# Performance work log

Measured on AMD Instinct MI355X. Metric: run time of the kernel, lower is better.

Reference implementation:

```python
"""Hybrid streaming-encoder trunk: DEPTH layers of a Griffin-style parallel-branch mixer
(chunked relative-bias attention + chunked gMLP spatial gating) followed by a SwiGLU FFN,
with pre-RMSNorm, plain residual adds and a final RMSNorm.

Inputs : x (BATCH, SEQ, D_MODEL) float32 plus per-layer parameters stacked on a leading DEPTH axis.
Output : (BATCH, SEQ, D_MODEL).
"""
import jax, jax.numpy as jnp
from jax import lax
import numpy as np

D_MODEL = 1024
BATCH = 4
SEQ = 4096
DEPTH = 2

CHUNK = 64
LEFT_CHUNKS = 8
BAND = (LEFT_CHUNKS + 1) * CHUNK
ATT_HEADS = 8
ATT_HEAD_DIM = 64
ATT_WIDTH = ATT_HEADS * ATT_HEAD_DIM
MAX_REL_DIST = 128
SGU_CHUNK = 128
SGU_GROUPS = 4
SGU_WIDTH = 512
SGU_GROUP_DIM = SGU_WIDTH // SGU_GROUPS
N_BRANCHES = 2
IN_WIDTH = 3 * ATT_WIDTH + 2 * SGU_WIDTH + N_BRANCHES * D_MODEL
D_FF = -(-(8 * D_MODEL) // (3 * 256)) * 256
EPS = 1e-6


def rmsnorm(x, g):
    xf = x.astype(jnp.float32)
    xf = xf * lax.rsqrt(jnp.mean(xf * xf, axis=-1, keepdims=True) + EPS)
    return (xf * g.astype(jnp.float32)).astype(x.dtype)


def layernorm(x, g, b):
    xf = x.astype(jnp.float32)
    mu = jnp.mean(xf, axis=-1, keepdims=True)
    var = jnp.mean(jnp.square(xf - mu), axis=-1, keepdims=True)
    y = (xf - mu) * lax.rsqrt(var + EPS) * g.astype(jnp.float32) + b.astype(jnp.float32)
    return y.astype(x.dtype)


def chunked_rel_attention(q, k, v, rel_bias):
    """q,k,v: (B, S, H, Dh); rel_bias: (H, 2*MAX_REL_DIST+1). Each chunk attends to its own
    chunk and the LEFT_CHUNKS previous chunks via a gathered key band. Returns (B, S, H*Dh)."""
    B, S, H, Dh = q.shape
    nc = S // CHUNK
    pad = LEFT_CHUNKS * CHUNK
    qc = q.reshape(B, nc, CHUNK, H, Dh)
    kp = jnp.pad(k, ((0, 0), (pad, 0), (0, 0), (0, 0)))
    vp = jnp.pad(v, ((0, 0), (pad, 0), (0, 0), (0, 0)))
    band_idx = jnp.arange(nc)[:, None] * CHUNK + jnp.arange(BAND)[None, :]
    kb = kp[:, band_idx]
    vb = vp[:, band_idx]
    scores = jnp.einsum('bcqhd,bckhd->bhcqk', qc, kb).astype(jnp.float32) * (Dh ** -0.5)
    q_pos = pad + jnp.arange(CHUNK)
    k_pos = jnp.arange(BAND)
    rel = jnp.clip(q_pos[:, None] - k_pos[None, :], -MAX_REL_DIST, MAX_REL_DIST) + MAX_REL_DIST
    bias = rel_bias.astype(jnp.float32)[:, rel]
    scores = scores + bias[None, :, None, :, :]
    key_chunk = jnp.arange(nc)[:, None] - LEFT_CHUNKS + (k_pos // CHUNK)[None, :]
    valid = key_chunk >= 0
    scores = jnp.where(valid[None, None, :, None, :], scores, jnp.float32(-1e30))
    probs = jax.nn.softmax(scores, axis=-1).astype(v.dtype)
    out = jnp.einsum('bhcqk,bckhd->bcqhd', probs, vb)
    return out.reshape(B, S, H * Dh)


def spatial_gating(u, v, ln_g, ln_b, w_s, b_s):
    """gMLP spatial gating over chunks of SGU_CHUNK positions: u * (W_s LN(v) + b), with W_s a
    lower-triangular (diagonal included) position-mixing matrix per channel group.
    u, v: (B, S, SGU_WIDTH); w_s: (G, T, T) [to, from]; b_s: (G, T)."""
    B, S, _ = v.shape
    ng = S // SGU_CHUNK
    v = layernorm(v, ln_g, ln_b)
    vg = v.reshape(B, ng, SGU_CHUNK, SGU_GROUPS, SGU_GROUP_DIM)
    causal = jnp.tril(jnp.ones((SGU_CHUNK, SGU_CHUNK), dtype=bool))
    w = jnp.where(causal[None], w_s, jnp.zeros_like(w_s))
    mixed = jnp.einsum('gts,bnsgd->bntgd', w, vg) + b_s.T[None, None, :, :, None]
    return u * mixed.reshape(B, S, SGU_WIDTH)


def setup_inputs(seed: int = 0) -> dict:
    key = jax.random.key(seed)
    ks = jax.random.split(key, 16)
    f32 = jnp.float32

    def nrm(k, shape, scale):
        return jax.random.normal(k, shape, f32) * scale

    x = nrm(ks[0], (BATCH, SEQ, D_MODEL), 1.0)
    norm_mix = 1.0 + nrm(ks[1], (DEPTH, D_MODEL), 0.02)
    w_in = nrm(ks[2], (DEPTH, D_MODEL, IN_WIDTH), D_MODEL ** -0.5)
    att_rel_bias = nrm(ks[3], (DEPTH, ATT_HEADS, 2 * MAX_REL_DIST + 1), 0.1)
    sgu_norm_gain = 1.0 + nrm(ks[4], (DEPTH, SGU_WIDTH), 0.02)
    sgu_norm_bias = nrm(ks[5], (DEPTH, SGU_WIDTH), 0.02)
    sgu_w = nrm(ks[6], (DEPTH, SGU_GROUPS, SGU_CHUNK, SGU_CHUNK), 0.5 * SGU_CHUNK ** -0.5)
    sgu_b = 1.0 + nrm(ks[7], (DEPTH, SGU_GROUPS, SGU_CHUNK), 0.02)
    w_br_att = nrm(ks[8], (DEPTH, ATT_WIDTH, D_MODEL), ATT_WIDTH ** -0.5)
    w_br_sgu = nrm(ks[9], (DEPTH, SGU_WIDTH, D_MODEL), SGU_WIDTH ** -0.5)
    b_gate = nrm(ks[10], (DEPTH, N_BRANCHES, D_MODEL), 0.02)
    w_out = nrm(ks[11], (DEPTH, D_MODEL, D_MODEL), D_MODEL ** -0.5)
    norm_ffn = 1.0 + nrm(ks[12], (DEPTH, D_MODEL), 0.02)
    w_ffn_in = nrm(ks[13], (DEPTH, D_MODEL, 2 * D_FF), D_MODEL ** -0.5)
    w_ffn_out = nrm(ks[14], (DEPTH, D_FF, D_MODEL), D_FF ** -0.5)
    norm_final = 1.0 + nrm(ks[15], (D_MODEL,), 0.02)
    return {"x": x, "norm_mix": norm_mix, "w_in": w_in, "att_rel_bias": att_rel_bias,
            "sgu_norm_gain": sgu_norm_gain, "sgu_norm_bias": sgu_norm_bias,
            "sgu_w": sgu_w, "sgu_b": sgu_b, "w_br_att": w_br_att, "w_br_sgu": w_br_sgu,
            "b_gate": b_gate, "w_out": w_out, "norm_ffn": norm_ffn,
            "w_ffn_in": w_ffn_in, "w_ffn_out": w_ffn_out, "norm_final": norm_final}


def reference(x, norm_mix, w_in, att_rel_bias, sgu_norm_gain, sgu_norm_bias, sgu_w, sgu_b,
              w_br_att, w_br_sgu, b_gate, w_out, norm_ffn, w_ffn_in, w_ffn_out, norm_final):
    B, S, D = x.shape
    h = x
    for l in range(DEPTH):
        xn = rmsnorm(h, norm_mix[l])
        proj = xn @ w_in[l]
        q, k, v, u, vs, gate_logits = jnp.split(
            proj, np.cumsum([ATT_WIDTH, ATT_WIDTH, ATT_WIDTH, SGU_WIDTH, SGU_WIDTH]).tolist(), axis=-1)
        q = q.reshape(B, S, ATT_HEADS, ATT_HEAD_DIM)
        k = k.reshape(B, S, ATT_HEADS, ATT_HEAD_DIM)
        v = v.reshape(B, S, ATT_HEADS, ATT_HEAD_DIM)
        att = chunked_rel_attention(q, k, v, att_rel_bias[l])
        sgu = spatial_gating(jax.nn.gelu(u), jax.nn.gelu(vs), sgu_norm_gain[l], sgu_norm_bias[l],
                             sgu_w[l], sgu_b[l])
        br_att = att @ w_br_att[l]
        br_sgu = sgu @ w_br_sgu[l]
        gates = jax.nn.sigmoid(gate_logits.reshape(B, S, N_BRANCHES, D) + b_gate[l])
        merged = gates[:, :, 0] * br_att + gates[:, :, 1] * br_sgu
        h = h + merged @ w_out[l]
        hn = rmsnorm(h, norm_ffn[l])
        g, up = jnp.split(hn @ w_ffn_in[l], 2, axis=-1)
        h = h + (jax.nn.silu(g) * up) @ w_ffn_out[l]
    return rmsnorm(h, norm_final)
```

## Files before the change

### kernel.hip

```cpp
#include <hip/hip_runtime.h>
#include <cstdio>
#include <cstdint>

#ifndef MK_LAUNCHES
#define MK_LAUNCHES 1
#endif

#ifndef PROBE_REP
#define PROBE_REP (-1)
#endif
#ifndef PROBE_SUB
#define PROBE_SUB 0
#endif
#ifndef PROBE_BARS
#define PROBE_BARS 0
#endif

#define LAS __attribute__((address_space(3)))
#define GAS __attribute__((address_space(1)))
typedef unsigned short bf16_t;
typedef short bf16x8 __attribute__((ext_vector_type(8)));
typedef short s16x4 __attribute__((ext_vector_type(4)));
typedef float f32x2 __attribute__((ext_vector_type(2)));
typedef float f32x4 __attribute__((ext_vector_type(4)));
typedef float f32x16 __attribute__((ext_vector_type(16)));
typedef unsigned u32x2 __attribute__((ext_vector_type(2)));
typedef unsigned u32x4 __attribute__((ext_vector_type(4)));
typedef __bf16 bf16x2_t __attribute__((ext_vector_type(2)));
typedef _Float16 f16x2_t __attribute__((ext_vector_type(2)));

constexpr int M = 16384, D = 1024, SEQ = 4096, NBATCH = 4, DEPTH = 2;
constexpr int AW = 512, SW = 512, INW = 4608, DFF = 2816, NH = 8;
constexpr float EPS = 1e-6f;
constexpr float LOG2E = 1.4426950408889634f;
constexpr float QSCALE = 0.125f * LOG2E;
constexpr int NWAVES = 8, NTHREADS = 512;
constexpr int KP = 576;

constexpr size_t MiB = 1u << 20;
constexpr size_t WS_CTL = 0, CTL_ZERO_BYTES = 64 * 1024;
constexpr size_t WS_STATS = 1 * MiB;
constexpr size_t WS_SGWB = 1 * MiB + 512 * 1024;
constexpr size_t WS_R2 = 1 * MiB + 768 * 1024;
constexpr size_t WS_W = 2 * MiB, W_LAYER = 30 * MiB;
constexpr size_t W_IN = 0, W_BR = 9 * MiB, W_OUT = 11 * MiB, W_FI = 13 * MiB, W_FO = 24 * MiB;
constexpr size_t WS_XN = 64 * MiB;
constexpr size_t WS_Q = 96 * MiB, WS_K = 112 * MiB, WS_VT = 128 * MiB, WS_UG = 144 * MiB, WS_VGT = 162 * MiB, WS_G0 = 184 * MiB, WS_G1 = 216 * MiB;
constexpr size_t WS_MG = 96 * MiB;
constexpr size_t WS_ACT = 96 * MiB;
constexpr size_t WS_END = 248 * MiB;
constexpr int CW_BAR = 1024;

__device__ __forceinline__ unsigned pk_bf16(float lo, float hi) { f32x2 v = {lo, hi}; bf16x2_t b = __builtin_convertvector(v, bf16x2_t); return __builtin_bit_cast(unsigned, b); }
__device__ __forceinline__ unsigned pk_f16(float lo, float hi) { f32x2 v = {lo, hi}; f16x2_t b = __builtin_convertvector(v, f16x2_t); return __builtin_bit_cast(unsigned, b); }
__device__ __forceinline__ float bf_lo(unsigned w) { return __uint_as_float(w << 16); }
__device__ __forceinline__ float bf_hi(unsigned w) { return __uint_as_float(w & 0xffff0000u); }
__device__ __forceinline__ float h_lo(unsigned w) { f16x2_t h = __builtin_bit_cast(f16x2_t, w); return (float)h[0]; }
__device__ __forceinline__ float h_hi(unsigned w) { f16x2_t h = __builtin_bit_cast(f16x2_t, w); return (float)h[1]; }
__device__ __forceinline__ float fexp2(float x) { return __builtin_amdgcn_exp2f(x); }
__device__ __forceinline__ float frcp(float x) { return __builtin_amdgcn_rcpf(x); }
__device__ __forceinline__ float sigmoidf_(float z) { return frcp(1.f + fexp2(-LOG2E * z)); }
__device__ __forceinline__ float gelu_tanh(float x) { const float t = x * (1.f + 0.044715f * x * x) * (-2.302208198f); return x * frcp(1.f + fexp2(t)); }
__device__ __forceinline__ float wave_sum(float v) {
#pragma unroll
    for (int o = 1; o < 64; o <<= 1) v += __shfl_xor(v, o);
    return v;
}
__device__ __forceinline__ int crow(int r, int hi) { return (r & 3) + 8 * (r >> 2) + 4 * hi; }

namespace pg8 {
constexpr int BM = 256, BK = 64, HALF = 128, HTB = HALF * BK * 2, STAGE_BYTES = 8 * HTB;
__host__ __device__ __forceinline__ int lds_byte(int r, int c) { const int st = (r >> 4) * 2 + (c >> 5), rr = r & 15, cc = c & 31, ob = rr * 64 + cc * 2; return st * 1024 + (ob ^ (((ob >> 9) & 1) << 5)); }
__host__ __device__ __forceinline__ void stage_rc(int b, int& R, int& C) { const int st = b / 1024, sb = b % 1024, swz = sb ^ (((sb >> 9) & 1) << 5); R = (st >> 1) * 16 + swz / 64; C = (st & 1) * 32 + (swz % 64) / 2; }
__host__ __device__ __forceinline__ int perm32(int rho) { const int n = rho >> 4, i = rho & 15; return 8 * (i >> 2) + 4 * n + (i & 3); }

struct Unit { const char* A; const char* B; int kind, r0, c0; };

template <class Epi, class Sched>
__device__ __forceinline__ void gemm_phase(LAS unsigned char* lds, const int K, const Sched& S, const Epi& E) {
    int tid = threadIdx.x; asm volatile("" : "+v"(tid));
    const int wid = __builtin_amdgcn_readfirstlane(tid >> 6), lane = tid & 63, wr = wid >> 2, wc = wid & 3, fr = lane & 15, fq = lane >> 4;
    const int nt = K / BK;
    unsigned voffA[2], voffB[2];
#pragma unroll
    for (int i = 0; i < 2; ++i) { int R, C; stage_rc(tid * 16 + i * 8192, R, C); const int Rb = (R & ~31) + perm32(R & 31);
        voffA[i] = (unsigned)(R * K + C) * 2u; voffB[i] = (unsigned)(Rb * K + C) * 2u; }
    const size_t kstep = (size_t)(BK * 2);
    const size_t hstep = (size_t)HALF * K * 2;
    const unsigned ldsw = (unsigned)wid * 1024u;
    const int aoff = lds_byte(wr * 64 + fr, fq * 8), boff = lds_byte(wc * 32 + fr, fq * 8);
#define PG8_SA(b, h) (((b) * 2 + (h)) * HTB)
#define PG8_SB(b, h) ((4 + (b) * 2 + (h)) * HTB)
#define PG8_STAGE(bufoff, gbase, voff) do { _Pragma("unroll") for (int _i = 0; _i < 2; ++_i) \
        __builtin_amdgcn_global_load_lds((const unsigned*)((const char*)(gbase) + (voff)[_i]), (LAS unsigned*)(lds + (bufoff) + ldsw + _i * 8192), 16, 0, 0); } while (0)
#define PG8_LDA(dst, b, h) do { _Pragma("unroll") for (int m = 0; m < 4; ++m) _Pragma("unroll") for (int k = 0; k < 2; ++k) dst[m][k] = *(const LAS bf16x8*)(lds + PG8_SA(b, h) + aoff + m * 2048 + k * 1024); } while (0)
#define PG8_LDB(dst, b, h) do { _Pragma("unroll") for (int n = 0; n < 2; ++n) _Pragma("unroll") for (int k = 0; k < 2; ++k) dst[n][k] = *(const LAS bf16x8*)(lds + PG8_SB(b, h) + boff + n * 2048 + k * 1024); } while (0)
#define PG8_MMA(ai, bj, At, Bt) do { __builtin_amdgcn_s_setprio(1); _Pragma("unroll") for (int m = 0; m < 4; ++m) _Pragma("unroll") for (int n = 0; n < 2; ++n) _Pragma("unroll") for (int k = 0; k < 2; ++k) \
        acc[ai][bj][m][n] = __builtin_amdgcn_mfma_f32_16x16x32_bf16(Bt[n][k], At[m][k], acc[ai][bj][m][n], 0, 0, 0); __builtin_amdgcn_s_setprio(0); } while (0)
#define PG8_WAIT_V(n) asm volatile("s_waitcnt vmcnt(" #n ")" ::: "memory")
#define PG8_WAIT_L(n) asm volatile("s_waitcnt lgkmcnt(" #n ")" ::: "memory")
#define PG8_BAR __builtin_amdgcn_s_barrier()
#define PG8_SCHED __builtin_amdgcn_sched_barrier(0)
    Unit cur, nxt; int ui = 0;
    if (!S.next(0, cur)) return;
    f32x4 acc[2][2][4][2];
#pragma unroll
    for (int a = 0; a < 2; ++a)
#pragma unroll
        for (int b = 0; b < 2; ++b)
#pragma unroll
            for (int m = 0; m < 4; ++m)
#pragma unroll
                for (int n = 0; n < 2; ++n) acc[a][b][m][n] = (f32x4){0.f, 0.f, 0.f, 0.f};
    bf16x8 At[4][2], B0[2][2], B1[2][2];
    const char* cA = cur.A; const char* cB = cur.B;
    PG8_STAGE(PG8_SB(0, 0), cB, voffB); PG8_STAGE(PG8_SB(0, 1), cB + hstep, voffB); PG8_STAGE(PG8_SA(0, 0), cA, voffA); PG8_STAGE(PG8_SA(0, 1), cA + hstep, voffA);
    if (wr == 1) PG8_BAR;
    PG8_WAIT_V(2); PG8_BAR;
    PG8_STAGE(PG8_SB(1, 0), cB + kstep, voffB); PG8_STAGE(PG8_SA(1, 0), cA + kstep, voffA); PG8_STAGE(PG8_SB(1, 1), cB + hstep + kstep, voffB);
    PG8_WAIT_V(6); PG8_BAR;
    for (;;) {
        const bool has_next = S.next(ui + 1, nxt);
        const char* nA = has_next ? nxt.A : cA; const char* nB = has_next ? nxt.B : cB;
        for (int t = 0; t < nt; t += 2) {
            if (Epi::MID_T > 0 && t == Epi::MID_T) E.mid(acc, cur, wr, wc, fr, fq);
            const bool last = (t == nt - 2);
            const char* a1 = cA + (size_t)(t + 1) * kstep;
            const char* a2 = last ? nA : cA + (size_t)(t + 2) * kstep; const char* b2 = last ? nB : cB + (size_t)(t + 2) * kstep;
            const char* a3 = a2 + kstep; const char* b3 = b2 + kstep;
            PG8_LDB(B0, 0, 0); PG8_LDB(B1, 0, 1); PG8_SCHED; PG8_LDA(At, 0, 0); PG8_STAGE(PG8_SA(1, 1), a1 + hstep, voffA);
            PG8_WAIT_V(8); PG8_WAIT_L(0); PG8_BAR; PG8_MMA(0, 0, At, B0); PG8_MMA(0, 1, At, B1); PG8_BAR; PG8_SCHED;
            PG8_LDA(At, 0, 1); PG8_STAGE(PG8_SB(0, 0), b2, voffB); PG8_STAGE(PG8_SB(0, 1), b2 + hstep, voffB); PG8_STAGE(PG8_SA(0, 0), a2, voffA);
            PG8_WAIT_V(8); PG8_WAIT_L(0); PG8_BAR; PG8_MMA(1, 0, At, B0); PG8_MMA(1, 1, At, B1); PG8_BAR; PG8_SCHED;
            PG8_LDB(B0, 1, 0); PG8_LDB(B1, 1, 1); PG8_SCHED; PG8_LDA(At, 1, 0); PG8_STAGE(PG8_SA(0, 1), a2 + hstep, voffA);
            PG8_WAIT_V(8); PG8_WAIT_L(0); PG8_BAR; PG8_MMA(0, 0, At, B0); PG8_MMA(0, 1, At, B1); PG8_BAR; PG8_SCHED;
            PG8_LDA(At, 1, 1); PG8_STAGE(PG8_SB(1, 0), b3, voffB); PG8_STAGE(PG8_SB(1, 1), b3 + hstep, voffB); PG8_STAGE(PG8_SA(1, 0), a3, voffA);
            PG8_WAIT_V(8); PG8_WAIT_L(0); PG8_BAR; PG8_MMA(1, 0, At, B0); PG8_MMA(1, 1, At, B1); PG8_BAR; PG8_SCHED;
        }
        if (wr == 0) PG8_BAR;
        E(acc, cur, wr, wc, fr, fq);
        if (!has_next) break;
#pragma unroll
        for (int a = 0; a < 2; ++a)
#pragma unroll
            for (int b = 0; b < 2; ++b)
#pragma unroll
                for (int m = 0; m < 4; ++m)
#pragma unroll
                    for (int n = 0; n < 2; ++n) acc[a][b][m][n] = (f32x4){0.f, 0.f, 0.f, 0.f};
        cur = nxt; cA = nA; cB = nB; ++ui;
        if (wr == 1) PG8_BAR;
    }
    PG8_WAIT_V(0);
    PG8_BAR;
#undef PG8_SA
#undef PG8_SB
#undef PG8_STAGE
#undef PG8_LDA
#undef PG8_LDB
#undef PG8_MMA
#undef PG8_WAIT_V
#undef PG8_WAIT_L
#undef PG8_BAR
#undef PG8_SCHED
}
}
using pg8::Unit;

enum { K_Q = 0, K_K = 1, K_U = 2, K_G0 = 3, K_G1 = 4, K_VT = 5, K_VGT = 6 };

struct Epi1 {
    static constexpr int MID_T = 0;
    unsigned char* ws; const float* bgate;
    __device__ __forceinline__ void mid(f32x4 (&)[2][2][4][2], const Unit&, int, int, int, int) const {}
    __device__ __forceinline__ void operator()(const f32x4 (&acc)[2][2][4][2], const Unit& u, int wr, int wc, int fr, int fq) const {
        const int kind = u.kind;
        int rowb = u.r0 + wr * 64 + fr, colb = u.c0 + wc * 32 + 8 * fq;
        asm volatile("" : "+v"(rowb), "+v"(colb));
        if (kind == K_Q || kind == K_K || kind == K_U) {
            bf16_t* O = (bf16_t*)(ws + (kind == K_Q ? WS_Q : (kind == K_K ? WS_K : WS_UG)));
            const float sc = kind == K_Q ? QSCALE : 1.f;
#pragma unroll
            for (int ai = 0; ai < 2; ++ai)
#pragma unroll
                for (int m = 0; m < 4; ++m) { const int tok = rowb + ai * 128 + m * 16;
#pragma unroll
                    for (int bj = 0; bj < 2; ++bj) { f32x4 v0 = acc[ai][bj][m][0], v1 = acc[ai][bj][m][1]; const int col = colb + bj * 128;
                        bf16_t* dst = kind == K_U ? O + (unsigned)(tok * KP + col) : O + (unsigned)((((tok >> 5) * 8 + (col >> 6)) * 4 + ((col >> 4) & 3)) * 512 + ((col >> 3) & 1) * 256 + (tok & 31) * 8);
                        if (kind == K_U) {
#pragma unroll
                            for (int e = 0; e < 4; ++e) { v0[e] = gelu_tanh(v0[e]); v1[e] = gelu_tanh(v1[e]); } }
                        else { v0 = v0 * sc; v1 = v1 * sc; }
                        u32x4 w; w.x = pk_bf16(v0[0], v0[1]); w.y = pk_bf16(v0[2], v0[3]); w.z = pk_bf16(v1[0], v1[1]); w.w = pk_bf16(v1[2], v1[3]);
                        *(u32x4*)dst = w; } }
        } else if (kind == K_G0 || kind == K_G1) {
            unsigned short* O = (unsigned short*)(ws + (kind == K_G0 ? WS_G0 : WS_G1)); const float* bg = bgate + (kind == K_G0 ? 0 : D);
#pragma unroll
            for (int bj = 0; bj < 2; ++bj) { const f32x4 bv0 = *(const f32x4*)(bg + colb + bj * 128), bv1 = *(const f32x4*)(bg + colb + bj * 128 + 4);
#pragma unroll
                for (int ai = 0; ai < 2; ++ai)
#pragma unroll
                    for (int m = 0; m < 4; ++m) { f32x4 v0 = acc[ai][bj][m][0] + bv0, v1 = acc[ai][bj][m][1] + bv1;
#pragma unroll
                        for (int e = 0; e < 4; ++e) { v0[e] = sigmoidf_(v0[e]); v1[e] = sigmoidf_(v1[e]); }
                        u32x4 w; w.x = pk_f16(v0[0], v0[1]); w.y = pk_f16(v0[2], v0[3]); w.z = pk_f16(v1[0], v1[1]); w.w = pk_f16(v1[2], v1[3]);
                        *(u32x4*)(O + (unsigned)((rowb + ai * 128 + m * 16) * 1024 + colb + bj * 128)) = w; } }
        } else if (kind == K_VT) {
            bf16_t* VT = (bf16_t*)(ws + WS_VT);
#pragma unroll
            for (int ai = 0; ai < 2; ++ai)
#pragma unroll
                for (int m = 0; m < 4; ++m) { const int ch = rowb + ai * 128 + m * 16, hd = ch >> 6, dd = ch & 63;
#pragma unroll
                    for (int bj = 0; bj < 2; ++bj) { const f32x4 v0 = acc[ai][bj][m][0], v1 = acc[ai][bj][m][1]; const int t8 = colb + bj * 128;
                        const unsigned f = (unsigned)(((((t8 >> 6) * 8 + hd) * 2 + (dd >> 5)) * 2 + ((t8 >> 5) & 1)) * 2 + ((t8 >> 4) & 1));
                        bf16_t* dst = VT + f * 512 + (dd & 31) * 8 + 4 * ((t8 >> 3) & 1);
                        u32x2 w0, w1; w0.x = pk_bf16(v0[0], v0[1]); w0.y = pk_bf16(v0[2], v0[3]); w1.x = pk_bf16(v1[0], v1[1]); w1.y = pk_bf16(v1[2], v1[3]);
                        *(u32x2*)dst = w0; *(u32x2*)(dst + 256) = w1; } }
        } else {
            bf16_t* VGT = (bf16_t*)(ws + WS_VGT); f32x2* stats = (f32x2*)(ws + WS_STATS);
            const int slot = (u.r0 >> 8) * 2 + wr;
#pragma unroll
            for (int bj = 0; bj < 2; ++bj)
#pragma unroll
                for (int n = 0; n < 2; ++n) {
                    f32x4 s0 = (f32x4){0.f, 0.f, 0.f, 0.f}, q0 = s0; const int t4 = colb + bj * 128 + 4 * n;
#pragma unroll
                    for (int ai = 0; ai < 2; ++ai)
#pragma unroll
                        for (int m = 0; m < 4; ++m) { f32x4 v0 = acc[ai][bj][m][n]; const int ch = rowb + ai * 128 + m * 16;
#pragma unroll
                            for (int e = 0; e < 4; ++e) v0[e] = gelu_tanh(v0[e]);
                            s0 += v0; q0 += v0 * v0;
                            u32x2 w; w.x = pk_bf16(v0[0], v0[1]); w.y = pk_bf16(v0[2], v0[3]);
                            *(u32x2*)(VGT + (unsigned)(((t4 >> 4) * 16 + (ch >> 5)) * 512 + ((t4 >> 3) & 1) * 256 + (ch & 31) * 8 + (t4 & 4))) = w; }
#pragma unroll
                    for (int e = 0; e < 4; ++e) { float a = s0[e], b = q0[e];
#pragma unroll
                        for (int o = 1; o < 16; o <<= 1) { a += __shfl_xor(a, o); b += __shfl_xor(b, o); }
                        if (fr == 0) stats[(size_t)(t4 + e) * 4 + slot] = (f32x2){a, b}; }
                    asm volatile("" ::: "memory");
                }
        }
    }
};

struct Epi2 {
    static constexpr int MID_T = 8;
    const unsigned short *G0, *G1; bf16_t* MG;
    __device__ __forceinline__ void mid(f32x4 (&acc)[2][2][4][2], const Unit& u, int wr, int wc, int fr, int fq) const {
        int rowb = u.r0 + wr * 64 + fr, colb = u.c0 + wc * 32 + 8 * fq;
        asm volatile("" : "+v"(rowb), "+v"(colb));
#pragma unroll
        for (int ai = 0; ai < 2; ++ai)
#pragma unroll
            for (int m = 0; m < 4; ++m) { const size_t off = (size_t)(rowb + ai * 128 + m * 16) * 1024 + colb;
#pragma unroll
                for (int bj = 0; bj < 2; ++bj) { const u32x4 a = *(const u32x4*)(G0 + off + bj * 128), b = *(const u32x4*)(G1 + off + bj * 128);
                    f32x4 r0, r1;
                    r0[0] = h_lo(a.x) * frcp(h_lo(b.x)); r0[1] = h_hi(a.x) * frcp(h_hi(b.x)); r0[2] = h_lo(a.y) * frcp(h_lo(b.y)); r0[3] = h_hi(a.y) * frcp(h_hi(b.y));
                    r1[0] = h_lo(a.z) * frcp(h_lo(b.z)); r1[1] = h_hi(a.z) * frcp(h_hi(b.z)); r1[2] = h_lo(a.w) * frcp(h_lo(b.w)); r1[3] = h_hi(a.w) * frcp(h_hi(b.w));
                    acc[ai][bj][m][0] *= r0; acc[ai][bj][m][1] *= r1; }
                asm volatile("" ::: "memory"); }
    }
    __device__ __forceinline__ void operator()(const f32x4 (&acc)[2][2][4][2], const Unit& u, int wr, int wc, int fr, int fq) const {
        const int rowb = u.r0 + wr * 64 + fr, colb = u.c0 + wc * 32 + 8 * fq;
#pragma unroll
        for (int ai = 0; ai < 2; ++ai)
#pragma unroll
            for (int m = 0; m < 4; ++m) { const size_t off = (size_t)(rowb + ai * 128 + m * 16) * 1024 + colb;
#pragma unroll
                for (int bj = 0; bj < 2; ++bj) { const u32x4 b = *(const u32x4*)(G1 + off + bj * 128);
                    const f32x4 v0 = acc[ai][bj][m][0], v1 = acc[ai][bj][m][1];
                    u32x4 w; w.x = pk_bf16(v0[0] * h_lo(b.x), v0[1] * h_hi(b.x)); w.y = pk_bf16(v0[2] * h_lo(b.y), v0[3] * h_hi(b.y));
                    w.z = pk_bf16(v1[0] * h_lo(b.z), v1[1] * h_hi(b.z)); w.w = pk_bf16(v1[2] * h_lo(b.w), v1[3] * h_hi(b.w));
                    *(u32x4*)(MG + off + bj * 128) = w; }
                asm volatile("" ::: "memory"); }
    }
};

struct Epi3 {
    static constexpr int MID_T = 0;
    const float* base; float* out;
    __device__ __forceinline__ void mid(f32x4 (&)[2][2][4][2], const Unit&, int, int, int, int) const {}
    __device__ __forceinline__ void operator()(const f32x4 (&acc)[2][2][4][2], const Unit& u, int wr, int wc, int fr, int fq) const {
        const int rowb = u.r0 + wr * 64 + fr, colb = u.c0 + wc * 32 + 8 * fq;
#pragma unroll
        for (int ai = 0; ai < 2; ++ai)
#pragma unroll
            for (int m = 0; m < 4; ++m) { const size_t off = (size_t)(rowb + ai * 128 + m * 16) * D + colb;
#pragma unroll
                for (int bj = 0; bj < 2; ++bj) { const f32x4 b0 = *(const f32x4*)(base + off + bj * 128), b1 = *(const f32x4*)(base + off + bj * 128 + 4);
                    *(f32x4*)(out + off + bj * 128) = b0 + acc[ai][bj][m][0]; *(f32x4*)(out + off + bj * 128 + 4) = b1 + acc[ai][bj][m][1]; }
                asm volatile("" ::: "memory"); }
    }
};

struct Epi4 {
    static constexpr int MID_T = 0;
    bf16_t* ACT;
    __device__ __forceinline__ void mid(f32x4 (&)[2][2][4][2], const Unit&, int, int, int, int) const {}
    __device__ __forceinline__ void operator()(const f32x4 (&acc)[2][2][4][2], const Unit& u, int wr, int wc, int fr, int fq) const {
        const int rowb = u.r0 + wr * 64 + fr, colb = u.c0 + wc * 32 + 8 * fq;
#pragma unroll
        for (int ai = 0; ai < 2; ++ai)
#pragma unroll
            for (int m = 0; m < 4; ++m) { const f32x4 g0 = acc[ai][0][m][0], g1 = acc[ai][0][m][1], u0 = acc[ai][1][m][0], u1 = acc[ai][1][m][1]; f32x4 v0, v1;
#pragma unroll
                for (int e = 0; e < 4; ++e) { v0[e] = g0[e] * sigmoidf_(g0[e]) * u0[e]; v1[e] = g1[e] * sigmoidf_(g1[e]) * u1[e]; }
                u32x4 w; w.x = pk_bf16(v0[0], v0[1]); w.y = pk_bf16(v0[2], v0[3]); w.z = pk_bf16(v1[0], v1[1]); w.w = pk_bf16(v1[2], v1[3]);
                *(u32x4*)(ACT + (size_t)(rowb + ai * 128 + m * 16) * DFF + colb) = w; }
    }
};

struct Sched1 {
    const bf16_t* XN; const bf16_t* WT; int G, c;
    __device__ __forceinline__ bool next(int i, Unit& u) const {
        const int L = i * G + c; if (L >= 1152) return false;
        const int x = L & 7, off = L >> 3;
        if (off < 112) { const int pm = 8 * x + (off & 7), t = off >> 3;
            const int wt = t < 4 ? t : (t < 6 ? t + 2 : t + 4);
            u.A = (const char*)(XN + (size_t)pm * 256 * D); u.B = (const char*)(WT + (size_t)wt * 256 * D); u.r0 = pm * 256;
            if (t < 2) { u.kind = K_Q; u.c0 = t * 256; } else if (t < 4) { u.kind = K_K; u.c0 = (t - 2) * 256; } else if (t < 6) { u.kind = K_U; u.c0 = (t - 4) * 256; }
            else if (t < 10) { u.kind = K_G0; u.c0 = (t - 6) * 256; } else { u.kind = K_G1; u.c0 = (t - 10) * 256; }
        } else { const int o2 = off - 112, pn = 8 * x + (o2 & 7), w = o2 >> 3;
            const int wt = w < 2 ? 4 + w : 6 + w;
            u.A = (const char*)(WT + (size_t)wt * 256 * D); u.B = (const char*)(XN + (size_t)pn * 256 * D);
            u.kind = w < 2 ? K_VT : K_VGT; u.r0 = (w & 1) * 256; u.c0 = pn * 256; }
        return true;
    }
};
struct SchedN {
    const bf16_t* A; const bf16_t* Bt; int K, nN, cw, G, c;
    __device__ __forceinline__ bool next(int i, Unit& u) const {
        const int L = i * G + c; if (L >= 64 * nN) return false;
        const int x = L & 7, off = L >> 3, pm = 8 * x + (off & 7), pn = off >> 3;
        u.A = (const char*)(A + (size_t)pm * 256 * K); u.B = (const char*)(Bt + (size_t)pn * 256 * K); u.kind = 0; u.r0 = pm * 256; u.c0 = pn * cw; return true;
    }
};

#define XB_TMO      128
#define XB_XCNT(j)  (256  + 64 * (j))
#define XB_XSUB(j)  (1280 + 64 * (j))
#define XB_XGEN(j)  (2304 + 64 * (j))
#define XB_TOP      3328
#define XB_TOPGEN   3392
#define XCD_BAR_WORDS 3456
#define XB_SPIN_CAP (1u << 18)
__device__ __forceinline__ unsigned xb_ld(unsigned* p)              { return __hip_atomic_load(p, __ATOMIC_RELAXED, __HIP_MEMORY_SCOPE_AGENT); }
__device__ __forceinline__ unsigned xb_add(unsigned* p, unsigned v) { return __hip_atomic_fetch_add(p, v, __ATOMIC_RELAXED, __HIP_MEMORY_SCOPE_AGENT); }
__device__ __forceinline__ unsigned xb_xcc_id() { return (unsigned)__builtin_amdgcn_s_getreg((3 << 11) | 20) & 0xFu; }
#define XB_SPIN(cond, bar) do { unsigned _sp = 0; while (cond) { __builtin_amdgcn_s_sleep(1); \
    if ((++_sp & 255u) == 0u) { if (xb_ld(&(bar)[XB_TMO])) break; if (_sp > XB_SPIN_CAP) { atomicAdd(&(bar)[XB_TMO], 1u); break; } } } } while (0)
struct XcdBarrier { unsigned* bar; unsigned x; volatile LAS unsigned* st; };
__device__ __forceinline__ XcdBarrier xcd_barrier_post(unsigned* bar, volatile LAS unsigned* st) {
    XcdBarrier b; b.bar = bar; b.x = xb_xcc_id(); b.st = st;
    if (threadIdx.x == 0) (void)xb_add(&bar[XB_XCNT(b.x)], 1u);
    return b;
}
__device__ __forceinline__ void xcd_barrier_complete(unsigned* bar, unsigned x, unsigned& nloc, unsigned& nx) {
    const unsigned G = gridDim.x * gridDim.y * gridDim.z;
    unsigned sum, cnt, mine, sp = 0u;
    for (;;) {
        sum = 0u; cnt = 0u; mine = 0u;
#pragma unroll
        for (unsigned j = 0; j < 16; ++j) { const unsigned c = xb_ld(&bar[XB_XCNT(j)]); sum += c; cnt += (c > 0u) ? 1u : 0u; mine = (j == x) ? c : mine; }
        if (sum == G) break;
        __builtin_amdgcn_s_sleep(1);
        if ((++sp & 255u) == 0u) { if (xb_ld(&bar[XB_TMO])) break; if (sp > XB_SPIN_CAP) { atomicAdd(&bar[XB_TMO], 1u); break; } }
    }
    nloc = mine > 0u ? mine : 1u; nx = cnt > 0u ? cnt : 1u;
}
__device__ __forceinline__ void xcd_barrier(const XcdBarrier& b) {
    asm volatile("s_waitcnt vmcnt(0)" ::: "memory");
    __syncthreads();
    if (threadIdx.x == 0) {
        unsigned* bar = b.bar;
        __builtin_amdgcn_s_waitcnt(0);
        unsigned nloc = b.st[0], nx = b.st[1];
        if (nloc == 0u) { xcd_barrier_complete(bar, b.x, nloc, nx); b.st[0] = nloc; b.st[1] = nx; }
        const unsigned old = xb_add(&bar[XB_XSUB(b.x)], 1u);
        const unsigned gen = old / nloc;
        if (old + 1u == (gen + 1u) * nloc) {
            __builtin_amdgcn_fence(__ATOMIC_RELEASE, "agent");
            asm volatile("s_waitcnt vmcnt(0)" ::: "memory");
            const unsigned og = xb_add(&bar[XB_TOP], 1u);
            const unsigned tg = og / nx;
            if (og + 1u == (tg + 1u) * nx) xb_add(&bar[XB_TOPGEN], 1u);
            else XB_SPIN(xb_ld(&bar[XB_TOPGEN]) == tg, bar);
            __builtin_amdgcn_fence(__ATOMIC_ACQUIRE, "agent");
            xb_add(&bar[XB_XGEN(b.x)], 1u);
            asm volatile("s_waitcnt vmcnt(0)" ::: "memory");
        } else {
            XB_SPIN(xb_ld(&bar[XB_XGEN(b.x)]) == gen, bar);
            __builtin_amdgcn_fence(__ATOMIC_ACQUIRE, "agent");
            asm volatile("s_waitcnt vmcnt(0)" ::: "memory");
        }
    }
    __syncthreads();
}

struct Args { const float* in[16]; float* out; unsigned char* ws; int ph_lo, ph_hi; };

__device__ __forceinline__ void transpose_item(const float* W, int N, bf16_t* WT, int ldk, int koff, int k0, int n0, int drow0, LAS float* scr, int lane) {
#pragma unroll 8
    for (int i = 0; i < 32; ++i) { const int kk = 2 * i + (lane >> 5); scr[kk * 33 + (lane & 31)] = W[(size_t)(k0 + kk) * N + n0 + (lane & 31)]; }
    asm volatile("s_waitcnt lgkmcnt(0)" ::: "memory");
    const int c = lane & 7;
#pragma unroll
    for (int j = 0; j < 4; ++j) { const int n = (lane >> 3) + 8 * j; const LAS float* s = scr + (8 * c) * 33 + n;
        u32x4 o; o.x = pk_bf16(s[0 * 33], s[1 * 33]); o.y = pk_bf16(s[2 * 33], s[3 * 33]); o.z = pk_bf16(s[4 * 33], s[5 * 33]); o.w = pk_bf16(s[6 * 33], s[7 * 33]);
        *(u32x4*)(WT + (size_t)(drow0 + n) * ldk + koff + k0 + 8 * c) = o; }
    asm volatile("s_waitcnt lgkmcnt(0)" ::: "memory");
}
__device__ __forceinline__ void rms_row_bf16(const float* xrow, const float* g, bf16_t* orow, int lane) {
    const f32x4* xr = (const f32x4*)xrow + lane; const f32x4* gr = (const f32x4*)g + lane;
    f32x4 v[4]; float s = 0.f;
#pragma unroll
    for (int j = 0; j < 4; ++j) { v[j] = xr[64 * j]; s += (v[j].x * v[j].x + v[j].y * v[j].y) + (v[j].z * v[j].z + v[j].w * v[j].w); }
    const float r = 1.0f / sqrtf(wave_sum(s) * (1.f / D) + EPS);
    u32x2* o8 = (u32x2*)orow + lane;
#pragma unroll
    for (int j = 0; j < 4; ++j) { const f32x4 q = gr[64 * j]; u32x2 w; w.x = pk_bf16(v[j].x * r * q.x, v[j].y * r * q.y); w.y = pk_bf16(v[j].z * r * q.z, v[j].w * r * q.w); o8[64 * j] = w; }
}
__device__ __forceinline__ void rms_row_f32(const float* xrow, const float* g, float* orow, int lane) {
    const f32x4* xr = (const f32x4*)xrow + lane; const f32x4* gr = (const f32x4*)g + lane;
    f32x4 v[4]; float s = 0.f;
#pragma unroll
    for (int j = 0; j < 4; ++j) { v[j] = xr[64 * j]; s += (v[j].x * v[j].x + v[j].y * v[j].y) + (v[j].z * v[j].z + v[j].w * v[j].w); }
    const float r = 1.0f / sqrtf(wave_sum(s) * (1.f / D) + EPS);
    f32x4* o = (f32x4*)orow + lane;
#pragma unroll
    for (int j = 0; j < 4; ++j) { const f32x4 q = gr[64 * j]; o[64 * j] = v[j] * r * q; }
}

constexpr float ATT_THR = 6.0f;
constexpr int TABN = 320, TAB_BYTES = 4 * TABN * 4;
__device__ __forceinline__ float halfmax(float m) { auto rr = __builtin_amdgcn_permlane32_swap(__float_as_uint(m), __float_as_uint(m), false, false); return fmaxf(__uint_as_float(rr[0]), __uint_as_float(rr[1])); }
#define MX3(a, b, c) __builtin_fmaxf(__builtin_fmaxf((a), (b)), (c))
template <int VAR> __device__ __forceinline__ void attn_unit(int b, int c, const bf16_t* Q, const bf16_t* Kb, const bf16_t* VT, bf16_t* AS, const float* relb, LAS float* tab, LAS unsigned char* qlds, int wid, int lane) {
    const int r32 = lane & 31, hi = lane >> 5;
    const int t0 = b * SEQ + 64 * c;
    const int kt0 = c >= 8 ? 0 : 8 - c;
    const bf16_t* kptr = Kb + ((ptrdiff_t)((t0 - 512) >> 5) * 8 + wid) * 2048 + lane * 8;
    const bf16_t* vptr = VT + ((ptrdiff_t)((t0 - 512) >> 6) * 8 + wid) * 4096 + lane * 8;
    bf16x8 kf[2][4];
#pragma unroll
    for (int kh = 0; kh < 2; ++kh)
#pragma unroll
        for (int d0 = 0; d0 < 4; ++d0) kf[kh][d0] = *(const bf16x8*)(kptr + (2 * kt0 + kh) * 16384 + d0 * 512);
    for (int i = lane; i < 4 * TABN; i += 64) { const int cc = i / TABN, k = i - cc * TABN; int e = 319 - (k + cc); e = e < 0 ? 0 : (e > 256 ? 256 : e); tab[i] = relb[wid * 257 + e] * LOG2E; }
    const float c256 = relb[wid * 257 + 256] * LOG2E;
#pragma unroll
    for (int qb = 0; qb < 2; ++qb)
#pragma unroll
        for (int d0 = 0; d0 < 4; ++d0) *(LAS bf16x8*)(qlds + (qb * 4 + d0) * 1024 + lane * 16) = *(const bf16x8*)(Q + ((size_t)((t0 >> 5) + qb) * 8 + wid) * 2048 + d0 * 512 + lane * 8);
    f32x16 o[2][2];
#pragma unroll
    for (int db = 0; db < 2; ++db)
#pragma unroll
        for (int qb = 0; qb < 2; ++qb)
#pragma unroll
            for (int r = 0; r < 16; ++r) o[db][qb][r] = 0.f;
    float mref[2] = {-1e30f, -1e30f}, lrun[2] = {0.f, 0.f};
    for (int kt = kt0; kt < 9; ++kt) {
        bf16x8 vf[2][2][2];
#pragma unroll
        for (int db = 0; db < 2; ++db)
#pragma unroll
            for (int kh = 0; kh < 2; ++kh)
#pragma unroll
                for (int s = 0; s < 2; ++s) vf[db][kh][s] = *(const bf16x8*)(vptr + ((VAR & 1) ? kt0 : kt) * 32768 + ((db * 2 + kh) * 2 + s) * 512);
        u32x4 pk[2][2][2];
        LAS unsigned char* qp = qlds + lane * 16; asm volatile("" : "+v"(qp));
#pragma unroll
        for (int qb = 0; qb < 2; ++qb) {
            f32x16 p0, p1; float cadd;
            if (kt < 6) { cadd = c256;
                const f32x16 z = {0.f, 0.f, 0.f, 0.f, 0.f, 0.f, 0.f, 0.f, 0.f, 0.f, 0.f, 0.f, 0.f, 0.f, 0.f, 0.f};
                { const bf16x8 qfr = *(const LAS bf16x8*)(qp + (qb * 4) * 1024);
                  p0 = __builtin_amdgcn_mfma_f32_32x32x16_bf16(kf[0][0], qfr, z, 0, 0, 0); p1 = __builtin_amdgcn_mfma_f32_32x32x16_bf16(kf[1][0], qfr, z, 0, 0, 0); }
#pragma unroll
                for (int d0 = 1; d0 < 4; ++d0) { const bf16x8 qfr = *(const LAS bf16x8*)(qp + (qb * 4 + d0) * 1024);
                    p0 = __builtin_amdgcn_mfma_f32_32x32x16_bf16(kf[0][d0], qfr, p0, 0, 0, 0); p1 = __builtin_amdgcn_mfma_f32_32x32x16_bf16(kf[1][d0], qfr, p1, 0, 0, 0); }
            } else { cadd = 0.f;
                const int a0 = 319 - (640 + 32 * qb + r32 - 64 * kt - 4 * hi), sh = a0 & 3;
                const LAS f32x4* tp = (const LAS f32x4*)(tab + sh * TABN + (a0 & ~3));
#pragma unroll
                for (int g4 = 0; g4 < 4; ++g4) { const f32x4 v0 = tp[2 * g4], v1 = tp[2 * g4 + 8];
#pragma unroll
                    for (int e = 0; e < 4; ++e) { p0[4 * g4 + e] = v0[e]; p1[4 * g4 + e] = v1[e]; } }
#pragma unroll
                for (int d0 = 0; d0 < 4; ++d0) { const bf16x8 qfr = *(const LAS bf16x8*)(qp + (qb * 4 + d0) * 1024);
                    p0 = __builtin_amdgcn_mfma_f32_32x32x16_bf16(kf[0][d0], qfr, p0, 0, 0, 0); p1 = __builtin_amdgcn_mfma_f32_32x32x16_bf16(kf[1][d0], qfr, p1, 0, 0, 0); }
            }
            if (qb == 1) {
                const int ktn = (VAR & 1) ? kt0 : (kt < 8 ? kt + 1 : 8);
                __builtin_amdgcn_sched_barrier(0);
#pragma unroll
                for (int kh = 0; kh < 2; ++kh)
#pragma unroll
                    for (int d0 = 0; d0 < 4; ++d0) kf[kh][d0] = *(const bf16x8*)(kptr + (2 * ktn + kh) * 16384 + d0 * 512);
                __builtin_amdgcn_sched_barrier(0);
            }
            float ma = MX3(p0[0], p0[1], p1[0]), mb = MX3(p0[2], p0[3], p1[1]); ma = MX3(ma, p1[2], p1[3]);
#pragma unroll
            for (int r = 4; r < 16; r += 4) { ma = MX3(ma, p0[r], p0[r + 1]); mb = MX3(mb, p0[r + 2], p0[r + 3]); ma = MX3(ma, p1[r], p1[r + 1]); mb = MX3(mb, p1[r + 2], p1[r + 3]); }
            const float mx = halfmax(fmaxf(ma, mb)) + cadd;
            if (__any(mx - mref[qb] > ATT_THR)) {
                const float nref = (mx - mref[qb] > ATT_THR) ? mx : mref[qb], alpha = fexp2(mref[qb] - nref);
                mref[qb] = nref; lrun[qb] *= alpha;
#pragma unroll
                for (int r = 0; r < 16; ++r) { o[0][qb][r] *= alpha; o[1][qb][r] *= alpha; }
            }
            const float sub = mref[qb] - cadd;
            float rs0 = 0.f, rs1 = 0.f;
#pragma unroll
            for (int r = 0; r < 16; ++r) { if (VAR & 2) { p0[r] = p0[r] - sub; p1[r] = p1[r] - sub; } else { p0[r] = fexp2(p0[r] - sub); p1[r] = fexp2(p1[r] - sub); } rs0 += p0[r]; rs1 += p1[r]; }
            lrun[qb] += rs0 + rs1;
#pragma unroll
            for (int s = 0; s < 2; ++s) {
                pk[qb][0][s] = (u32x4){pk_bf16(p0[8 * s], p0[8 * s + 1]), pk_bf16(p0[8 * s + 2], p0[8 * s + 3]), pk_bf16(p0[8 * s + 4], p0[8 * s + 5]), pk_bf16(p0[8 * s + 6], p0[8 * s + 7])};
                pk[qb][1][s] = (u32x4){pk_bf16(p1[8 * s], p1[8 * s + 1]), pk_bf16(p1[8 * s + 2], p1[8 * s + 3]), pk_bf16(p1[8 * s + 4], p1[8 * s + 5]), pk_bf16(p1[8 * s + 6], p1[8 * s + 7])};
            }
        }
#pragma unroll
        for (int db = 0; db < 2; ++db)
#pragma unroll
            for (int qb = 0; qb < 2; ++qb)
#pragma unroll
                for (int kh = 0; kh < 2; ++kh)
#pragma unroll
                    for (int s = 0; s < 2; ++s) { if (VAR & 8) { o[db][qb][0] += __uint_as_float(pk[qb][kh][s].x) + __uint_as_float((unsigned)vf[db][kh][s][0]); } else o[db][qb] = __builtin_amdgcn_mfma_f32_32x32x16_bf16(vf[db][kh][s], __builtin_bit_cast(bf16x8, pk[qb][kh][s]), o[db][qb], 0, 0, 0); }
    }
#pragma unroll
    for (int qb = 0; qb < 2; ++qb) {
        const float l = lrun[qb] + __shfl_xor(lrun[qb], 32), inv = 1.0f / l;
        bf16_t* orow = AS + (size_t)(t0 + 32 * qb + r32) * D + 64 * wid + 4 * hi;
#pragma unroll
        for (int db = 0; db < 2; ++db)
#pragma unroll
            for (int g4 = 0; g4 < 4; ++g4) { u32x2 w; w.x = pk_bf16(o[db][qb][4 * g4] * inv, o[db][qb][4 * g4 + 1] * inv); w.y = pk_bf16(o[db][qb][4 * g4 + 2] * inv, o[db][qb][4 * g4 + 3] * inv);
                if (!(VAR & 4) || inv == 12345.678f) *(u32x2*)(orow + 32 * db + 8 * g4) = w; }
    }
}
#undef MX3

__device__ __forceinline__ void sgu_task(int task, const bf16_t* VGT, const bf16_t* UG, const f32x2* stats, const bf16_t* SGWb, const float* R2, const float* bs, const float* lng, const float* lnb,
                                         bf16_t* AS, LAS f32x2* st  , int lane) {
    const int r32 = lane & 31, hi = lane >> 5;
    const int cb = task & 3, g = (task >> 2) & 3, n = task >> 4, tok0 = 128 * n;
    const bf16_t* vrow = VGT + ((size_t)(tok0 >> 4) * 16 + g * 4 + cb) * 512 + lane * 8;
    u32x4 raw[8];
#pragma unroll
    for (int s = 0; s < 8; ++s) raw[s] = *(const u32x4*)(vrow + s * 8192);
#pragma unroll
    for (int j = 0; j < 2; ++j) { const f32x2* sp = stats + (size_t)(tok0 + lane + 64 * j) * 4; const f32x2 a = sp[0], b = sp[1], c = sp[2], d = sp[3];
        const float S = (a.x + b.x) + (c.x + d.x), Q2 = (a.y + b.y) + (c.y + d.y), mu = S * (1.f / SW), var = fmaxf(Q2 * (1.f / SW) - mu * mu, 0.f);
        st[lane + 64 * j] = (f32x2){mu, 1.0f / sqrtf(var + EPS)}; }
    bf16x8 af[8];
#pragma unroll
    for (int s = 0; s < 8; ++s) {
        const LAS f32x4* sp = (const LAS f32x4*)(st + 16 * s + 8 * hi);
        const f32x4 m01 = sp[0], m23 = sp[1], m45 = sp[2], m67 = sp[3];
        u32x4 a;
        a.x = pk_bf16((bf_lo(raw[s].x) - m01[0]) * m01[1], (bf_hi(raw[s].x) - m01[2]) * m01[3]);
        a.y = pk_bf16((bf_lo(raw[s].y) - m23[0]) * m23[1], (bf_hi(raw[s].y) - m23[2]) * m23[3]);
        a.z = pk_bf16((bf_lo(raw[s].z) - m45[0]) * m45[1], (bf_hi(raw[s].z) - m45[2]) * m45[3]);
        a.w = pk_bf16((bf_lo(raw[s].w) - m67[0]) * m67[1], (bf_hi(raw[s].w) - m67[2]) * m67[3]);
        af[s] = __builtin_bit_cast(bf16x8, a);
    }
#pragma unroll
    for (int tp = 0; tp < 2; ++tp) {
        bf16x8 wf[2][8];
#pragma unroll
        for (int tbi = 0; tbi < 2; ++tbi)
#pragma unroll
            for (int s = 0; s < 8; ++s) wf[tbi][s] = *(const bf16x8*)(SGWb + (((g * 4 + 2 * tp + tbi) * 8 + s) * 512) + lane * 8);
#pragma unroll
        for (int tbi = 0; tbi < 2; ++tbi) {
            const int t = 32 * (2 * tp + tbi) + r32;
            const size_t tok = (size_t)(tok0 + t);
            const float r2t = R2[g * 128 + t], bst = bs[g * 128 + t];
            u32x2 ugv[4];
#pragma unroll
            for (int q4 = 0; q4 < 4; ++q4) ugv[q4] = *(const u32x2*)(UG + tok * KP + 128 * g + 32 * cb + 8 * q4 + 4 * hi);
            f32x16 acc;
#pragma unroll
            for (int r = 0; r < 16; ++r) acc[r] = 0.f;
#pragma unroll
            for (int s = 0; s < 8; ++s) acc = __builtin_amdgcn_mfma_f32_32x32x16_bf16(af[s], wf[tbi][s], acc, 0, 0, 0);
#pragma unroll
            for (int q4 = 0; q4 < 4; ++q4) { const int ch = 128 * g + 32 * cb + 8 * q4 + 4 * hi;
                const f32x4 lg = *(const f32x4*)(lng + ch), lb = *(const f32x4*)(lnb + ch);
                const float v0 = bf_lo(ugv[q4].x) * (lg[0] * acc[4 * q4] + lb[0] * r2t + bst), v1 = bf_hi(ugv[q4].x) * (lg[1] * acc[4 * q4 + 1] + lb[1] * r2t + bst);
                const float v2 = bf_lo(ugv[q4].y) * (lg[2] * acc[4 * q4 + 2] + lb[2] * r2t + bst), v3 = bf_hi(ugv[q4].y) * (lg[3] * acc[4 * q4 + 3] + lb[3] * r2t + bst);
                u32x2 w; w.x = pk_bf16(v0, v1); w.y = pk_bf16(v2, v3);
                *(u32x2*)(AS + tok * D + 512 + ch) = w; }
        }
    }
}

constexpr int LDS_BYTES = 147456;
constexpr int MISC_OFF = 131072 + 320;

__global__ void __launch_bounds__(NTHREADS, 2) mega_fwd(Args args) {
    extern __shared__ __attribute__((aligned(16))) unsigned char lds_raw[];
    LAS unsigned char* lds = (LAS unsigned char*)lds_raw;
    volatile LAS unsigned* MISC = (volatile LAS unsigned*)(lds + MISC_OFF);
    const int tid = threadIdx.x, lane = tid & 63, wid = __builtin_amdgcn_readfirstlane(tid >> 6);
    const int G = gridDim.x, bx = blockIdx.x;
    const int vcu = (G % 8 == 0) ? (bx % 8) * (G / 8) + bx / 8 : bx;
    unsigned char* ws = args.ws;
    unsigned* ctl = (unsigned*)(ws + WS_CTL);
    for (int u = tid; u < (LDS_BYTES - 131072) / 4; u += NTHREADS) ((LAS unsigned*)(lds + 131072))[u] = 0u;
    __syncthreads();
    XcdBarrier bar; bar.bar = ctl + CW_BAR; bar.x = 0; bar.st = nullptr;
    if (MK_LAUNCHES == 1) bar = xcd_barrier_post(ctl + CW_BAR, MISC + 8);
    const int lo = args.ph_lo, hi_ = args.ph_hi;
#ifndef PH_MASK
#define PH_MASK 0x1ff
#endif
#define IN(k) (lo <= (k) && (k) < hi_)
#define PHON(j) ((PH_MASK >> (j)) & 1)
#define SEAM(k) do { if (MK_LAUNCHES == 1 && IN((k) + 1)) xcd_barrier(bar); } while (0)

    const float* x = args.in[0]; float* H = args.out;
#define P_XN   ((bf16_t*)(ws + WS_XN))
#define P_Q    ((bf16_t*)(ws + WS_Q))
#define P_K    ((bf16_t*)(ws + WS_K))
#define P_VT   ((bf16_t*)(ws + WS_VT))
#define P_UG   ((bf16_t*)(ws + WS_UG))
#define P_VGT  ((bf16_t*)(ws + WS_VGT))
#define P_G0   ((unsigned short*)(ws + WS_G0))
#define P_G1   ((unsigned short*)(ws + WS_G1))
#define P_MG   ((bf16_t*)(ws + WS_MG))
#define P_ACT  ((bf16_t*)(ws + WS_ACT))
#define P_STATS ((f32x2*)(ws + WS_STATS))
#define P_SGWB ((bf16_t*)(ws + WS_SGWB))
#define P_R2   ((float*)(ws + WS_R2))
    const int gw = vcu * NWAVES + wid, NGW = G * NWAVES;

    if (PHON(0) && IN(0)) { for (int rep_ = 0; rep_ < (PROBE_REP == 0 ? 2 : 1); ++rep_) {
        LAS float* scr = (LAS float*)(lds + wid * 16384);
        constexpr int I_IN = 16 * 144, I_BA = 8 * 32, I_BS = 8 * 32, I_OUT = 16 * 32, I_FI = 16 * 176, I_FO = 44 * 32, I_LAYER = I_IN + I_BA + I_BS + I_OUT + I_FI + I_FO;
        for (int it = gw; it < DEPTH * I_LAYER; it += NGW) {
            const int l = it / I_LAYER; int r = it % I_LAYER;
            unsigned char* wl = ws + WS_W + (size_t)l * W_LAYER;
            if (r < I_IN) { const int kb = r / 144, nb = r % 144; transpose_item(args.in[2] + (size_t)l * D * INW, INW, (bf16_t*)(wl + W_IN), D, 0, 64 * kb, 32 * nb, 32 * nb, scr, lane); continue; } r -= I_IN;
            if (r < I_BA) { const int kb = r / 32, nb = r % 32; transpose_item(args.in[8] + (size_t)l * AW * D, D, (bf16_t*)(wl + W_BR), D, 0, 64 * kb, 32 * nb, 32 * nb, scr, lane); continue; } r -= I_BA;
            if (r < I_BS) { const int kb = r / 32, nb = r % 32; transpose_item(args.in[9] + (size_t)l * SW * D, D, (bf16_t*)(wl + W_BR), D, 512, 64 * kb, 32 * nb, 32 * nb, scr, lane); continue; } r -= I_BS;
            if (r < I_OUT) { const int kb = r / 32, nb = r % 32; transpose_item(args.in[11] + (size_t)l * D * D, D, (bf16_t*)(wl + W_OUT), D, 0, 64 * kb, 32 * nb, 32 * nb, scr, lane); continue; } r -= I_OUT;
            if (r < I_FI) { const int kb = r / 176, nb = r % 176, n0 = 32 * nb;
                const int nn = n0 < DFF ? n0 : n0 - DFF, drow = 256 * (nn / 128) + (nn % 128) + (n0 < DFF ? 0 : 128);
                transpose_item(args.in[13] + (size_t)l * D * 2 * DFF, 2 * DFF, (bf16_t*)(wl + W_FI), D, 0, 64 * kb, n0, drow, scr, lane); continue; } r -= I_FI;
            { const int kb = r / 32, nb = r % 32; transpose_item(args.in[14] + (size_t)l * DFF * D, D, (bf16_t*)(wl + W_FO), DFF, 0, 64 * kb, 32 * nb, 32 * nb, scr, lane); }
        }
        for (int row = gw; row < DEPTH * 4 * 128; row += NGW) { const int t = row & 127; const float* wr_ = args.in[6] + (size_t)row * 128;
            const float a = (lane <= t) ? wr_[lane] : 0.f, b = (lane + 64 <= t) ? wr_[lane + 64] : 0.f;
            { const int lg = row >> 7;
              bf16_t* fb = P_SGWB + (size_t)((lg * 4 + (t >> 5)) * 8) * 512 + (t & 31) * 8;
              fb[(lane >> 4) * 512 + ((lane >> 3) & 1) * 256 + (lane & 7)] = (bf16_t)(pk_bf16(a, 0.f) & 0xffffu);
              fb[((lane + 64) >> 4) * 512 + ((lane >> 3) & 1) * 256 + (lane & 7)] = (bf16_t)(pk_bf16(b, 0.f) & 0xffffu); }
            const float s = wave_sum(a + b); if (lane == 0) P_R2[row] = s; }
        for (int m = gw; m < M; m += NGW) rms_row_bf16(x + (size_t)m * D, args.in[1], P_XN + (size_t)m * D, lane);
        }
        SEAM(0);
    }
    for (int l = 0; l < DEPTH; ++l) {
        const int pb = 1 + 8 * l;
        unsigned char* wl = ws + WS_W + (size_t)l * W_LAYER;
        if (PHON(1) && IN(pb + 0)) { for (int rep_ = 0; rep_ < (PROBE_REP == pb + 0 ? 2 : 1); ++rep_) {
            Sched1 S{P_XN, (const bf16_t*)(wl + W_IN), G, bx};
            Epi1 E{ws, args.in[10] + (size_t)l * 2 * D};
            pg8::gemm_phase<Epi1, Sched1>(lds, D, S, E);
            }
            SEAM(pb + 0);
        }
        if (PHON(2) && IN(pb + 1)) { for (int rep_ = 0; rep_ < (PROBE_REP == pb + 1 ? 2 : 1); ++rep_) {
            int tid = threadIdx.x; asm volatile("" : "+v"(tid));
            const int lane = tid & 63, wid = __builtin_amdgcn_readfirstlane(tid >> 6);
            if (rep_ == 1 && PROBE_SUB >= 16) { for (int uu = vcu; uu < 256; uu += G) attn_unit<(PROBE_SUB & 15) | 4>(uu >> 6, uu & 63, P_Q, P_K, P_VT, P_XN, args.in[3] + (size_t)l * NH * 257, (LAS float*)(lds + wid * TAB_BYTES), lds + 65536 + wid * 8192, wid, lane); }
            else if (rep_ == 0 || PROBE_SUB != 2) for (int uu = vcu; uu < 256; uu += G) attn_unit<0>(uu >> 6, uu & 63, P_Q, P_K, P_VT, P_XN, args.in[3] + (size_t)l * NH * 257, (LAS float*)(lds + wid * TAB_BYTES), lds + 65536 + wid * 8192, wid, lane);
            if (rep_ == 0 || (PROBE_SUB != 1 && PROBE_SUB < 16)) for (int task = vcu * NWAVES + wid; task < 2048; task += G * NWAVES) sgu_task(task, P_VGT, P_UG, P_STATS, P_SGWB + (size_t)l * 4 * 128 * 128, P_R2 + l * 512, args.in[7] + l * 512, args.in[4] + l * SW, args.in[5] + l * SW,
                                                           P_XN, (LAS f32x2*)(lds + 49152 + wid * 1024), lane);
            }
            SEAM(pb + 1);
        }
        if (PHON(3) && IN(pb + 2)) { for (int rep_ = 0; rep_ < (PROBE_REP == pb + 2 ? 2 : 1); ++rep_) {
            SchedN S{P_XN, (const bf16_t*)(wl + W_BR), D, 4, 256, G, bx};
            Epi2 E{P_G0, P_G1, P_MG};
            pg8::gemm_phase<Epi2, SchedN>(lds, D, S, E);
            }
            SEAM(pb + 2);
        }
        if (PHON(4) && IN(pb + 3)) { for (int rep_ = 0; rep_ < (PROBE_REP == pb + 3 ? 2 : 1); ++rep_) {
            SchedN S{P_MG, (const bf16_t*)(wl + W_OUT), D, 4, 256, G, bx};
            Epi3 E{l == 0 ? x : (const float*)H, H};
            pg8::gemm_phase<Epi3, SchedN>(lds, D, S, E);
            }
            SEAM(pb + 3);
        }
        if (PHON(5) && IN(pb + 4)) { for (int rep_ = 0; rep_ < (PROBE_REP == pb + 4 ? 2 : 1); ++rep_) {
            int lane = threadIdx.x & 63; asm volatile("" : "+v"(lane));
            for (int m = gw; m < M; m += NGW) rms_row_bf16(H + (size_t)m * D, args.in[12] + l * D, P_XN + (size_t)m * D, lane);
            }
            SEAM(pb + 4);
        }
        if (PHON(6) && IN(pb + 5)) { for (int rep_ = 0; rep_ < (PROBE_REP == pb + 5 ? 2 : 1); ++rep_) {
            SchedN S{P_XN, (const bf16_t*)(wl + W_FI), D, 22, 128, G, bx};
            Epi4 E{P_ACT};
            pg8::gemm_phase<Epi4, SchedN>(lds, D, S, E);
            }
            SEAM(pb + 5);
        }
        if (PHON(7) && IN(pb + 6)) { for (int rep_ = 0; rep_ < (PROBE_REP == pb + 6 ? 2 : 1); ++rep_) {
            SchedN S{P_ACT, (const bf16_t*)(wl + W_FO), DFF, 4, 256, G, bx};
            Epi3 E{H, rep_ == 0 ? H : (float*)(ws + 184 * MiB)};
            pg8::gemm_phase<Epi3, SchedN>(lds, DFF, S, E);
            }
            SEAM(pb + 6);
        }
        if (PHON(8) && IN(pb + 7)) { for (int rep_ = 0; rep_ < (PROBE_REP == pb + 7 ? 2 : 1); ++rep_) {
            int lane = threadIdx.x & 63; asm volatile("" : "+v"(lane));
            if (l + 1 < DEPTH) { for (int m = gw; m < M; m += NGW) rms_row_bf16(H + (size_t)m * D, args.in[1] + (l + 1) * D, P_XN + (size_t)m * D, lane); if (rep_ + 1 == (PROBE_REP == pb + 7 ? 2 : 1)) SEAM(pb + 7); }
            else { for (int m = gw; m < M; m += NGW) rms_row_f32(H + (size_t)m * D, args.in[15], H + (size_t)m * D, lane); }
        } }
    }
    if (MK_LAUNCHES == 1) for (int i_ = 0; i_ < PROBE_BARS; ++i_) xcd_barrier(bar);
#undef IN
#undef SEAM
}

extern "C" void kernel_launch(void* const* d_in, const int* in_sizes, int n_in, void* d_out, int out_size, void* d_ws, size_t ws_size, hipStream_t stream) {
    static int grid = 0;
    if (grid == 0) {
        if (n_in != 16 || out_size != M * D || ws_size < WS_END) { fprintf(stderr, "kernel_launch: unexpected shapes (n_in %d, out %d, ws %zu)\n", n_in, out_size, ws_size); grid = -1; return; }
        int dev = 0, cus = 0, per_cu = 0;
        if (hipGetDevice(&dev) != hipSuccess || hipDeviceGetAttribute(&cus, hipDeviceAttributeMultiprocessorCount, dev) != hipSuccess) { grid = -1; return; }
        if (hipFuncSetAttribute((const void*)mega_fwd, hipFuncAttributeMaxDynamicSharedMemorySize, LDS_BYTES) != hipSuccess) { fprintf(stderr, "kernel_launch: hipFuncSetAttribute failed\n"); grid = -1; return; }
        if (hipOccupancyMaxActiveBlocksPerMultiprocessor(&per_cu, (const void*)mega_fwd, NTHREADS, LDS_BYTES) != hipSuccess || per_cu < 1) { fprintf(stderr, "kernel_launch: occupancy query says %d blocks per CU\n", per_cu); (void)hipGetLastError(); grid = -1; return; }
        grid = cus;
    }
    if (grid < 0) return;
    (void)hipMemsetAsync((char*)d_ws + WS_CTL, 0, CTL_ZERO_BYTES, stream);
    Args a{};
    for (int i = 0; i < 16; ++i) a.in[i] = (const float*)d_in[i];
    a.out = (float*)d_out; a.ws = (unsigned char*)d_ws;
    constexpr int NPH = 1 + 8 * DEPTH;
    if (MK_LAUNCHES == 1) { a.ph_lo = 0; a.ph_hi = NPH; hipLaunchKernelGGL(mega_fwd, dim3(grid), dim3(NTHREADS), LDS_BYTES, stream, a); }
    else for (int p = 0; p < NPH; ++p) { a.ph_lo = p; a.ph_hi = p + 1; hipLaunchKernelGGL(mega_fwd, dim3(grid), dim3(NTHREADS), LDS_BYTES, stream, a); }
}
```

Baseline: 1.307 ms.

## Fold RMSNorm into GEMM epilogues via per-row sum-of-squares and bf16 residual

The residual stream is now kept in bf16, and the residual-add epilogues emit partial per-row sums of squares. The RMSNorm gains are folded into the transposed weights, and each row's rstd is applied in the consumer GEMM epilogue from a table in shared memory. This removes the standalone RMSNorm passes, and the global barriers around them, between the mixer and FFN and between layers. It also halves residual read/write traffic. In exchange the residual is stored at bf16 precision, there is a new assumption that the CU count is a multiple of 8, and the unit schedule must align rows to the per-XCD rstd tables.

```diff
diff --git a/kernel.hip b/kernel.hip
--- a/kernel.hip
+++ b/kernel.hip
@@ -39,6 +39,7 @@
 
 constexpr size_t MiB = 1u << 20;
 constexpr size_t WS_CTL = 0, CTL_ZERO_BYTES = 64 * 1024;
+constexpr size_t WS_SSQ = 62 * MiB;
 constexpr size_t WS_STATS = 1 * MiB;
 constexpr size_t WS_SGWB = 1 * MiB + 512 * 1024;
 constexpr size_t WS_R2 = 1 * MiB + 768 * 1024;
@@ -171,7 +172,7 @@
 
 struct Epi1 {
     static constexpr int MID_T = 0;
-    unsigned char* ws; const float* bgate;
+    unsigned char* ws; const float* bgate; const LAS float* rs; int tok_base;
     __device__ __forceinline__ void mid(f32x4 (&)[2][2][4][2], const Unit&, int, int, int, int) const {}
     __device__ __forceinline__ void operator()(const f32x4 (&acc)[2][2][4][2], const Unit& u, int wr, int wc, int fr, int fq) const {
         const int kind = u.kind;
@@ -183,9 +184,9 @@
 #pragma unroll
             for (int ai = 0; ai < 2; ++ai)
 #pragma unroll
-                for (int m = 0; m < 4; ++m) { const int tok = rowb + ai * 128 + m * 16;
-#pragma unroll
-                    for (int bj = 0; bj < 2; ++bj) { f32x4 v0 = acc[ai][bj][m][0], v1 = acc[ai][bj][m][1]; const int col = colb + bj * 128;
+                for (int m = 0; m < 4; ++m) { const int tok = rowb + ai * 128 + m * 16; const float rsv = rs[tok - tok_base];
+#pragma unroll
+                    for (int bj = 0; bj < 2; ++bj) { f32x4 v0 = acc[ai][bj][m][0] * rsv, v1 = acc[ai][bj][m][1] * rsv; const int col = colb + bj * 128;
                         bf16_t* dst = kind == K_U ? O + (unsigned)(tok * KP + col) : O + (unsigned)((((tok >> 5) * 8 + (col >> 6)) * 4 + ((col >> 4) & 3)) * 512 + ((col >> 3) & 1) * 256 + (tok & 31) * 8);
                         if (kind == K_U) {
 #pragma unroll
@@ -200,7 +201,7 @@
 #pragma unroll
                 for (int ai = 0; ai < 2; ++ai)
 #pragma unroll
-                    for (int m = 0; m < 4; ++m) { f32x4 v0 = acc[ai][bj][m][0] + bv0, v1 = acc[ai][bj][m][1] + bv1;
+                    for (int m = 0; m < 4; ++m) { const float rsv = rs[rowb + ai * 128 + m * 16 - tok_base]; f32x4 v0 = acc[ai][bj][m][0] * rsv + bv0, v1 = acc[ai][bj][m][1] * rsv + bv1;
 #pragma unroll
                         for (int e = 0; e < 4; ++e) { v0[e] = sigmoidf_(v0[e]); v1[e] = sigmoidf_(v1[e]); }
                         u32x4 w; w.x = pk_f16(v0[0], v0[1]); w.y = pk_f16(v0[2], v0[3]); w.z = pk_f16(v1[0], v1[1]); w.w = pk_f16(v1[2], v1[3]);
@@ -212,7 +213,8 @@
 #pragma unroll
                 for (int m = 0; m < 4; ++m) { const int ch = rowb + ai * 128 + m * 16, hd = ch >> 6, dd = ch & 63;
 #pragma unroll
-                    for (int bj = 0; bj < 2; ++bj) { const f32x4 v0 = acc[ai][bj][m][0], v1 = acc[ai][bj][m][1]; const int t8 = colb + bj * 128;
+                    for (int bj = 0; bj < 2; ++bj) { const int t8 = colb + bj * 128; const LAS f32x4* rp = (const LAS f32x4*)(rs + (t8 - tok_base));
+                        const f32x4 v0 = acc[ai][bj][m][0] * rp[0], v1 = acc[ai][bj][m][1] * rp[1];
                         const unsigned f = (unsigned)(((((t8 >> 6) * 8 + hd) * 2 + (dd >> 5)) * 2 + ((t8 >> 5) & 1)) * 2 + ((t8 >> 4) & 1));
                         bf16_t* dst = VT + f * 512 + (dd & 31) * 8 + 4 * ((t8 >> 3) & 1);
                         u32x2 w0, w1; w0.x = pk_bf16(v0[0], v0[1]); w0.y = pk_bf16(v0[2], v0[3]); w1.x = pk_bf16(v1[0], v1[1]); w1.y = pk_bf16(v1[2], v1[3]);
@@ -225,10 +227,11 @@
 #pragma unroll
                 for (int n = 0; n < 2; ++n) {
                     f32x4 s0 = (f32x4){0.f, 0.f, 0.f, 0.f}, q0 = s0; const int t4 = colb + bj * 128 + 4 * n;
+                    const f32x4 rs4 = *(const LAS f32x4*)(rs + (t4 - tok_base));
 #pragma unroll
                     for (int ai = 0; ai < 2; ++ai)
 #pragma unroll
-                        for (int m = 0; m < 4; ++m) { f32x4 v0 = acc[ai][bj][m][n]; const int ch = rowb + ai * 128 + m * 16;
+                        for (int m = 0; m < 4; ++m) { f32x4 v0 = acc[ai][bj][m][n] * rs4; const int ch = rowb + ai * 128 + m * 16;
 #pragma unroll
                             for (int e = 0; e < 4; ++e) v0[e] = gelu_tanh(v0[e]);
                             s0 += v0; q0 += v0 * v0;
@@ -252,60 +255,82 @@
         int rowb = u.r0 + wr * 64 + fr, colb = u.c0 + wc * 32 + 8 * fq;
         asm volatile("" : "+v"(rowb), "+v"(colb));
 #pragma unroll
-        for (int ai = 0; ai < 2; ++ai)
-#pragma unroll
-            for (int m = 0; m < 4; ++m) { const size_t off = (size_t)(rowb + ai * 128 + m * 16) * 1024 + colb;
-#pragma unroll
-                for (int bj = 0; bj < 2; ++bj) { const u32x4 a = *(const u32x4*)(G0 + off + bj * 128), b = *(const u32x4*)(G1 + off + bj * 128);
-                    f32x4 r0, r1;
-                    r0[0] = h_lo(a.x) * frcp(h_lo(b.x)); r0[1] = h_hi(a.x) * frcp(h_hi(b.x)); r0[2] = h_lo(a.y) * frcp(h_lo(b.y)); r0[3] = h_hi(a.y) * frcp(h_hi(b.y));
-                    r1[0] = h_lo(a.z) * frcp(h_lo(b.z)); r1[1] = h_hi(a.z) * frcp(h_hi(b.z)); r1[2] = h_lo(a.w) * frcp(h_lo(b.w)); r1[3] = h_hi(a.w) * frcp(h_hi(b.w));
+        for (int ai = 0; ai < 2; ++ai) {
+            u32x4 a[4][2], b[4][2];
+#pragma unroll
+            for (int m = 0; m < 4; ++m)
+#pragma unroll
+                for (int bj = 0; bj < 2; ++bj) { const unsigned off = (unsigned)((rowb + ai * 128 + m * 16) * 1024 + colb + bj * 128); a[m][bj] = *(const u32x4*)(G0 + off); b[m][bj] = *(const u32x4*)(G1 + off); }
+#pragma unroll
+            for (int m = 0; m < 4; ++m)
+#pragma unroll
+                for (int bj = 0; bj < 2; ++bj) { const u32x4 aa = a[m][bj], bb = b[m][bj]; f32x4 r0, r1;
+                    r0[0] = h_lo(aa.x) * frcp(h_lo(bb.x)); r0[1] = h_hi(aa.x) * frcp(h_hi(bb.x)); r0[2] = h_lo(aa.y) * frcp(h_lo(bb.y)); r0[3] = h_hi(aa.y) * frcp(h_hi(bb.y));
+                    r1[0] = h_lo(aa.z) * frcp(h_lo(bb.z)); r1[1] = h_hi(aa.z) * frcp(h_hi(bb.z)); r1[2] = h_lo(aa.w) * frcp(h_lo(bb.w)); r1[3] = h_hi(aa.w) * frcp(h_hi(bb.w));
                     acc[ai][bj][m][0] *= r0; acc[ai][bj][m][1] *= r1; }
-                asm volatile("" ::: "memory"); }
+            asm volatile("" ::: "memory");
+        }
     }
     __device__ __forceinline__ void operator()(const f32x4 (&acc)[2][2][4][2], const Unit& u, int wr, int wc, int fr, int fq) const {
         const int rowb = u.r0 + wr * 64 + fr, colb = u.c0 + wc * 32 + 8 * fq;
 #pragma unroll
-        for (int ai = 0; ai < 2; ++ai)
-#pragma unroll
-            for (int m = 0; m < 4; ++m) { const size_t off = (size_t)(rowb + ai * 128 + m * 16) * 1024 + colb;
-#pragma unroll
-                for (int bj = 0; bj < 2; ++bj) { const u32x4 b = *(const u32x4*)(G1 + off + bj * 128);
-                    const f32x4 v0 = acc[ai][bj][m][0], v1 = acc[ai][bj][m][1];
-                    u32x4 w; w.x = pk_bf16(v0[0] * h_lo(b.x), v0[1] * h_hi(b.x)); w.y = pk_bf16(v0[2] * h_lo(b.y), v0[3] * h_hi(b.y));
-                    w.z = pk_bf16(v1[0] * h_lo(b.z), v1[1] * h_hi(b.z)); w.w = pk_bf16(v1[2] * h_lo(b.w), v1[3] * h_hi(b.w));
-                    *(u32x4*)(MG + off + bj * 128) = w; }
-                asm volatile("" ::: "memory"); }
+        for (int ai = 0; ai < 2; ++ai) {
+            u32x4 b[4][2];
+#pragma unroll
+            for (int m = 0; m < 4; ++m)
+#pragma unroll
+                for (int bj = 0; bj < 2; ++bj) b[m][bj] = *(const u32x4*)(G1 + (unsigned)((rowb + ai * 128 + m * 16) * 1024 + colb + bj * 128));
+#pragma unroll
+            for (int m = 0; m < 4; ++m)
+#pragma unroll
+                for (int bj = 0; bj < 2; ++bj) { const u32x4 bb = b[m][bj]; const f32x4 v0 = acc[ai][bj][m][0], v1 = acc[ai][bj][m][1];
+                    u32x4 w; w.x = pk_bf16(v0[0] * h_lo(bb.x), v0[1] * h_hi(bb.x)); w.y = pk_bf16(v0[2] * h_lo(bb.y), v0[3] * h_hi(bb.y));
+                    w.z = pk_bf16(v1[0] * h_lo(bb.z), v1[1] * h_hi(bb.z)); w.w = pk_bf16(v1[2] * h_lo(bb.w), v1[3] * h_hi(bb.w));
+                    *(u32x4*)(MG + (unsigned)((rowb + ai * 128 + m * 16) * 1024 + colb + bj * 128)) = w; }
+            asm volatile("" ::: "memory");
+        }
     }
 };
 
 struct Epi3 {
     static constexpr int MID_T = 0;
-    const float* base; float* out;
+    bf16_t* hb; float* ssq;
+    __device__ __forceinline__ void mid(f32x4 (&)[2][2][4][2], const Unit&, int, int, int, int) const {}
+    __device__ __forceinline__ void operator()(const f32x4 (&acc)[2][2][4][2], const Unit& u, int wr, int wc, int fr, int fq) const {
+        const int rowb = u.r0 + wr * 64 + fr, colb = u.c0 + wc * 32 + 8 * fq, slot = (u.c0 >> 8) * 4 + wc;
+        u32x4 bs[2][4][2];
+#pragma unroll
+        for (int ai = 0; ai < 2; ++ai)
+#pragma unroll
+            for (int m = 0; m < 4; ++m)
+#pragma unroll
+                for (int bj = 0; bj < 2; ++bj) bs[ai][m][bj] = *(const u32x4*)(hb + (unsigned)((rowb + ai * 128 + m * 16) * D + colb + bj * 128));
+#pragma unroll
+        for (int ai = 0; ai < 2; ++ai)
+#pragma unroll
+            for (int m = 0; m < 4; ++m) { const int row = rowb + ai * 128 + m * 16; float q = 0.f;
+#pragma unroll
+                for (int bj = 0; bj < 2; ++bj) { const u32x4 b = bs[ai][m][bj]; const f32x4 a0 = acc[ai][bj][m][0], a1 = acc[ai][bj][m][1];
+                    const float h0 = bf_lo(b.x) + a0[0], h1 = bf_hi(b.x) + a0[1], h2 = bf_lo(b.y) + a0[2], h3 = bf_hi(b.y) + a0[3], h4 = bf_lo(b.z) + a1[0], h5 = bf_hi(b.z) + a1[1], h6 = bf_lo(b.w) + a1[2], h7 = bf_hi(b.w) + a1[3];
+                    q += (h0 * h0 + h1 * h1) + (h2 * h2 + h3 * h3) + (h4 * h4 + h5 * h5) + (h6 * h6 + h7 * h7);
+                    u32x4 w; w.x = pk_bf16(h0, h1); w.y = pk_bf16(h2, h3); w.z = pk_bf16(h4, h5); w.w = pk_bf16(h6, h7);
+                    *(u32x4*)(hb + (unsigned)(row * D + colb + bj * 128)) = w; }
+                q += __shfl_xor(q, 16); q += __shfl_xor(q, 32);
+                if (fq == 0) ssq[(size_t)row * 16 + slot] = q; }
+    }
+};
+
+struct Epi4 {
+    static constexpr int MID_T = 0;
+    bf16_t* ACT; const LAS float* rs; int tok_base;
     __device__ __forceinline__ void mid(f32x4 (&)[2][2][4][2], const Unit&, int, int, int, int) const {}
     __device__ __forceinline__ void operator()(const f32x4 (&acc)[2][2][4][2], const Unit& u, int wr, int wc, int fr, int fq) const {
         const int rowb = u.r0 + wr * 64 + fr, colb = u.c0 + wc * 32 + 8 * fq;
 #pragma unroll
         for (int ai = 0; ai < 2; ++ai)
 #pragma unroll
-            for (int m = 0; m < 4; ++m) { const size_t off = (size_t)(rowb + ai * 128 + m * 16) * D + colb;
-#pragma unroll
-                for (int bj = 0; bj < 2; ++bj) { const f32x4 b0 = *(const f32x4*)(base + off + bj * 128), b1 = *(const f32x4*)(base + off + bj * 128 + 4);
-                    *(f32x4*)(out + off + bj * 128) = b0 + acc[ai][bj][m][0]; *(f32x4*)(out + off + bj * 128 + 4) = b1 + acc[ai][bj][m][1]; }
-                asm volatile("" ::: "memory"); }
-    }
-};
-
-struct Epi4 {
-    static constexpr int MID_T = 0;
-    bf16_t* ACT;
-    __device__ __forceinline__ void mid(f32x4 (&)[2][2][4][2], const Unit&, int, int, int, int) const {}
-    __device__ __forceinline__ void operator()(const f32x4 (&acc)[2][2][4][2], const Unit& u, int wr, int wc, int fr, int fq) const {
-        const int rowb = u.r0 + wr * 64 + fr, colb = u.c0 + wc * 32 + 8 * fq;
-#pragma unroll
-        for (int ai = 0; ai < 2; ++ai)
-#pragma unroll
-            for (int m = 0; m < 4; ++m) { const f32x4 g0 = acc[ai][0][m][0], g1 = acc[ai][0][m][1], u0 = acc[ai][1][m][0], u1 = acc[ai][1][m][1]; f32x4 v0, v1;
+            for (int m = 0; m < 4; ++m) { const float rsv = rs[rowb + ai * 128 + m * 16 - tok_base];
+                const f32x4 g0 = acc[ai][0][m][0] * rsv, g1 = acc[ai][0][m][1] * rsv, u0 = acc[ai][1][m][0] * rsv, u1 = acc[ai][1][m][1] * rsv; f32x4 v0, v1;
 #pragma unroll
                 for (int e = 0; e < 4; ++e) { v0[e] = g0[e] * sigmoidf_(g0[e]) * u0[e]; v1[e] = g1[e] * sigmoidf_(g1[e]) * u1[e]; }
                 u32x4 w; w.x = pk_bf16(v0[0], v0[1]); w.y = pk_bf16(v0[2], v0[3]); w.z = pk_bf16(v1[0], v1[1]); w.w = pk_bf16(v1[2], v1[3]);
@@ -402,9 +427,9 @@
 
 struct Args { const float* in[16]; float* out; unsigned char* ws; int ph_lo, ph_hi; };
 
-__device__ __forceinline__ void transpose_item(const float* W, int N, bf16_t* WT, int ldk, int koff, int k0, int n0, int drow0, LAS float* scr, int lane) {
+__device__ __forceinline__ void transpose_item(const float* W, int N, bf16_t* WT, int ldk, int koff, int k0, int n0, int drow0, LAS float* scr, int lane, const float* gain = nullptr) {
 #pragma unroll 8
-    for (int i = 0; i < 32; ++i) { const int kk = 2 * i + (lane >> 5); scr[kk * 33 + (lane & 31)] = W[(size_t)(k0 + kk) * N + n0 + (lane & 31)]; }
+    for (int i = 0; i < 32; ++i) { const int kk = 2 * i + (lane >> 5); const float gk = gain ? gain[k0 + kk] : 1.f; scr[kk * 33 + (lane & 31)] = W[(size_t)(k0 + kk) * N + n0 + (lane & 31)] * gk; }
     asm volatile("s_waitcnt lgkmcnt(0)" ::: "memory");
     const int c = lane & 7;
 #pragma unroll
@@ -422,6 +447,30 @@
     u32x2* o8 = (u32x2*)orow + lane;
 #pragma unroll
     for (int j = 0; j < 4; ++j) { const f32x4 q = gr[64 * j]; u32x2 w; w.x = pk_bf16(v[j].x * r * q.x, v[j].y * r * q.y); w.y = pk_bf16(v[j].z * r * q.z, v[j].w * r * q.w); o8[64 * j] = w; }
+}
+__device__ __forceinline__ void copy_row_bf16_ssq(const float* xrow, bf16_t* orow, float* ssqrow, int lane) {
+    const f32x4* xr = (const f32x4*)xrow + lane; f32x4 v[4]; float s = 0.f;
+#pragma unroll
+    for (int j = 0; j < 4; ++j) { v[j] = xr[64 * j]; s += (v[j].x * v[j].x + v[j].y * v[j].y) + (v[j].z * v[j].z + v[j].w * v[j].w); }
+    s = wave_sum(s);
+    u32x2* o8 = (u32x2*)orow + lane;
+#pragma unroll
+    for (int j = 0; j < 4; ++j) { u32x2 w; w.x = pk_bf16(v[j].x, v[j].y); w.y = pk_bf16(v[j].z, v[j].w); o8[64 * j] = w; }
+    if (lane < 16) ssqrow[lane] = lane == 0 ? s : 0.f;
+}
+__device__ __forceinline__ void load_rstd(LAS float* tab, const float* ssq, int x, int tid) {
+#pragma unroll
+    for (int j = 0; j < 4; ++j) { const int t = 512 * j + tid; const f32x4* p = (const f32x4*)(ssq + (size_t)(2048 * x + t) * 16);
+        const f32x4 a = (p[0] + p[1]) + (p[2] + p[3]); const float sq = (a[0] + a[1]) + (a[2] + a[3]);
+        tab[t] = 1.0f / sqrtf(sq * (1.f / D) + EPS); }
+    __syncthreads();
+}
+__device__ __forceinline__ void final_row(const bf16_t* hrow, const float* ssqrow, const float* g, float* orow, int lane) {
+    const f32x4* sp = (const f32x4*)ssqrow; const f32x4 a = (sp[0] + sp[1]) + (sp[2] + sp[3]); const float r = 1.0f / sqrtf(((a[0] + a[1]) + (a[2] + a[3])) * (1.f / D) + EPS);
+    const u32x4* hr = (const u32x4*)hrow + lane; const f32x4* gr = (const f32x4*)g; f32x4* o = (f32x4*)orow;
+#pragma unroll
+    for (int j = 0; j < 2; ++j) { const u32x4 w = hr[64 * j]; const f32x4 g0 = gr[(64 * j + lane) * 2], g1 = gr[(64 * j + lane) * 2 + 1];
+        o[(64 * j + lane) * 2] = (f32x4){bf_lo(w.x), bf_hi(w.x), bf_lo(w.y), bf_hi(w.y)} * r * g0; o[(64 * j + lane) * 2 + 1] = (f32x4){bf_lo(w.z), bf_hi(w.z), bf_lo(w.w), bf_hi(w.w)} * r * g1; }
 }
 __device__ __forceinline__ void rms_row_f32(const float* xrow, const float* g, float* orow, int lane) {
     const f32x4* xr = (const f32x4*)xrow + lane; const f32x4* gr = (const f32x4*)g + lane;
@@ -603,6 +652,7 @@
 
 constexpr int LDS_BYTES = 147456;
 constexpr int MISC_OFF = 131072 + 320;
+constexpr int RS_OFF = 131072 + 1024;
 
 __global__ void __launch_bounds__(NTHREADS, 2) mega_fwd(Args args) {
     extern __shared__ __attribute__((aligned(16))) unsigned char lds_raw[];
@@ -626,7 +676,8 @@
 #define SEAM(k) do { if (MK_LAUNCHES == 1 && IN((k) + 1)) xcd_barrier(bar); } while (0)
 
     const float* x = args.in[0]; float* H = args.out;
-#define P_XN   ((bf16_t*)(ws + WS_XN))
+#define P_HB   ((bf16_t*)(ws + WS_XN))
+#define P_AS   ((bf16_t*)args.out)
 #define P_Q    ((bf16_t*)(ws + WS_Q))
 #define P_K    ((bf16_t*)(ws + WS_K))
 #define P_VT   ((bf16_t*)(ws + WS_VT))
@@ -647,13 +698,13 @@
         for (int it = gw; it < DEPTH * I_LAYER; it += NGW) {
             const int l = it / I_LAYER; int r = it % I_LAYER;
             unsigned char* wl = ws + WS_W + (size_t)l * W_LAYER;
-            if (r < I_IN) { const int kb = r / 144, nb = r % 144; transpose_item(args.in[2] + (size_t)l * D * INW, INW, (bf16_t*)(wl + W_IN), D, 0, 64 * kb, 32 * nb, 32 * nb, scr, lane); continue; } r -= I_IN;
+            if (r < I_IN) { const int kb = r / 144, nb = r % 144; transpose_item(args.in[2] + (size_t)l * D * INW, INW, (bf16_t*)(wl + W_IN), D, 0, 64 * kb, 32 * nb, 32 * nb, scr, lane, args.in[1] + l * D); continue; } r -= I_IN;
             if (r < I_BA) { const int kb = r / 32, nb = r % 32; transpose_item(args.in[8] + (size_t)l * AW * D, D, (bf16_t*)(wl + W_BR), D, 0, 64 * kb, 32 * nb, 32 * nb, scr, lane); continue; } r -= I_BA;
             if (r < I_BS) { const int kb = r / 32, nb = r % 32; transpose_item(args.in[9] + (size_t)l * SW * D, D, (bf16_t*)(wl + W_BR), D, 512, 64 * kb, 32 * nb, 32 * nb, scr, lane); continue; } r -= I_BS;
             if (r < I_OUT) { const int kb = r / 32, nb = r % 32; transpose_item(args.in[11] + (size_t)l * D * D, D, (bf16_t*)(wl + W_OUT), D, 0, 64 * kb, 32 * nb, 32 * nb, scr, lane); continue; } r -= I_OUT;
             if (r < I_FI) { const int kb = r / 176, nb = r % 176, n0 = 32 * nb;
                 const int nn = n0 < DFF ? n0 : n0 - DFF, drow = 256 * (nn / 128) + (nn % 128) + (n0 < DFF ? 0 : 128);
-                transpose_item(args.in[13] + (size_t)l * D * 2 * DFF, 2 * DFF, (bf16_t*)(wl + W_FI), D, 0, 64 * kb, n0, drow, scr, lane); continue; } r -= I_FI;
+                transpose_item(args.in[13] + (size_t)l * D * 2 * DFF, 2 * DFF, (bf16_t*)(wl + W_FI), D, 0, 64 * kb, n0, drow, scr, lane, args.in[12] + l * D); continue; } r -= I_FI;
             { const int kb = r / 32, nb = r % 32; transpose_item(args.in[14] + (size_t)l * DFF * D, D, (bf16_t*)(wl + W_FO), DFF, 0, 64 * kb, 32 * nb, 32 * nb, scr, lane); }
         }
         for (int row = gw; row < DEPTH * 4 * 128; row += NGW) { const int t = row & 127; const float* wr_ = args.in[6] + (size_t)row * 128;
@@ -663,7 +714,7 @@
               fb[(lane >> 4) * 512 + ((lane >> 3) & 1) * 256 + (lane & 7)] = (bf16_t)(pk_bf16(a, 0.f) & 0xffffu);
               fb[((lane + 64) >> 4) * 512 + ((lane >> 3) & 1) * 256 + (lane & 7)] = (bf16_t)(pk_bf16(b, 0.f) & 0xffffu); }
             const float s = wave_sum(a + b); if (lane == 0) P_R2[row] = s; }
-        for (int m = gw; m < M; m += NGW) rms_row_bf16(x + (size_t)m * D, args.in[1], P_XN + (size_t)m * D, lane);
+        for (int m = gw; m < M; m += NGW) copy_row_bf16_ssq(x + (size_t)m * D, P_HB + (size_t)m * D, (float*)(ws + WS_SSQ) + (size_t)m * 16, lane);
         }
         SEAM(0);
     }
@@ -671,8 +722,9 @@
         const int pb = 1 + 8 * l;
         unsigned char* wl = ws + WS_W + (size_t)l * W_LAYER;
         if (PHON(1) && IN(pb + 0)) { for (int rep_ = 0; rep_ < (PROBE_REP == pb + 0 ? 2 : 1); ++rep_) {
-            Sched1 S{P_XN, (const bf16_t*)(wl + W_IN), G, bx};
-            Epi1 E{ws, args.in[10] + (size_t)l * 2 * D};
+            load_rstd((LAS float*)(lds + RS_OFF), (const float*)(ws + WS_SSQ), bx & 7, threadIdx.x);
+            Sched1 S{P_HB, (const bf16_t*)(wl + W_IN), G, bx};
+            Epi1 E{ws, args.in[10] + (size_t)l * 2 * D, (const LAS float*)(lds + RS_OFF), 2048 * (bx & 7)};
             pg8::gemm_phase<Epi1, Sched1>(lds, D, S, E);
             }
             SEAM(pb + 0);
@@ -680,15 +732,15 @@
         if (PHON(2) && IN(pb + 1)) { for (int rep_ = 0; rep_ < (PROBE_REP == pb + 1 ? 2 : 1); ++rep_) {
             int tid = threadIdx.x; asm volatile("" : "+v"(tid));
             const int lane = tid & 63, wid = __builtin_amdgcn_readfirstlane(tid >> 6);
-            if (rep_ == 1 && PROBE_SUB >= 16) { for (int uu = vcu; uu < 256; uu += G) attn_unit<(PROBE_SUB & 15) | 4>(uu >> 6, uu & 63, P_Q, P_K, P_VT, P_XN, args.in[3] + (size_t)l * NH * 257, (LAS float*)(lds + wid * TAB_BYTES), lds + 65536 + wid * 8192, wid, lane); }
-            else if (rep_ == 0 || PROBE_SUB != 2) for (int uu = vcu; uu < 256; uu += G) attn_unit<0>(uu >> 6, uu & 63, P_Q, P_K, P_VT, P_XN, args.in[3] + (size_t)l * NH * 257, (LAS float*)(lds + wid * TAB_BYTES), lds + 65536 + wid * 8192, wid, lane);
+            if (rep_ == 1 && PROBE_SUB >= 16) { for (int uu = vcu; uu < 256; uu += G) attn_unit<(PROBE_SUB & 15) | 4>(uu >> 6, uu & 63, P_Q, P_K, P_VT, P_AS, args.in[3] + (size_t)l * NH * 257, (LAS float*)(lds + wid * TAB_BYTES), lds + 65536 + wid * 8192, wid, lane); }
+            else if (rep_ == 0 || PROBE_SUB != 2) for (int uu = vcu; uu < 256; uu += G) attn_unit<0>(uu >> 6, uu & 63, P_Q, P_K, P_VT, P_AS, args.in[3] + (size_t)l * NH * 257, (LAS float*)(lds + wid * TAB_BYTES), lds + 65536 + wid * 8192, wid, lane);
             if (rep_ == 0 || (PROBE_SUB != 1 && PROBE_SUB < 16)) for (int task = vcu * NWAVES + wid; task < 2048; task += G * NWAVES) sgu_task(task, P_VGT, P_UG, P_STATS, P_SGWB + (size_t)l * 4 * 128 * 128, P_R2 + l * 512, args.in[7] + l * 512, args.in[4] + l * SW, args.in[5] + l * SW,
-                                                           P_XN, (LAS f32x2*)(lds + 49152 + wid * 1024), lane);
+                                                           P_AS, (LAS f32x2*)(lds + 49152 + wid * 1024), lane);
             }
             SEAM(pb + 1);
         }
         if (PHON(3) && IN(pb + 2)) { for (int rep_ = 0; rep_ < (PROBE_REP == pb + 2 ? 2 : 1); ++rep_) {
-            SchedN S{P_XN, (const bf16_t*)(wl + W_BR), D, 4, 256, G, bx};
+            SchedN S{P_AS, (const bf16_t*)(wl + W_BR), D, 4, 256, G, bx};
             Epi2 E{P_G0, P_G1, P_MG};
             pg8::gemm_phase<Epi2, SchedN>(lds, D, S, E);
             }
@@ -696,36 +748,30 @@
         }
         if (PHON(4) && IN(pb + 3)) { for (int rep_ = 0; rep_ < (PROBE_REP == pb + 3 ? 2 : 1); ++rep_) {
             SchedN S{P_MG, (const bf16_t*)(wl + W_OUT), D, 4, 256, G, bx};
-            Epi3 E{l == 0 ? x : (const float*)H, H};
+            Epi3 E{rep_ == 0 ? P_HB : (bf16_t*)(ws + 184 * MiB), rep_ == 0 ? (float*)(ws + WS_SSQ) : (float*)(ws + 244 * MiB)};
             pg8::gemm_phase<Epi3, SchedN>(lds, D, S, E);
             }
             SEAM(pb + 3);
         }
-        if (PHON(5) && IN(pb + 4)) { for (int rep_ = 0; rep_ < (PROBE_REP == pb + 4 ? 2 : 1); ++rep_) {
-            int lane = threadIdx.x & 63; asm volatile("" : "+v"(lane));
-            for (int m = gw; m < M; m += NGW) rms_row_bf16(H + (size_t)m * D, args.in[12] + l * D, P_XN + (size_t)m * D, lane);
-            }
-            SEAM(pb + 4);
-        }
         if (PHON(6) && IN(pb + 5)) { for (int rep_ = 0; rep_ < (PROBE_REP == pb + 5 ? 2 : 1); ++rep_) {
-            SchedN S{P_XN, (const bf16_t*)(wl + W_FI), D, 22, 128, G, bx};
-            Epi4 E{P_ACT};
+            load_rstd((LAS float*)(lds + RS_OFF), (const float*)(ws + WS_SSQ), bx & 7, threadIdx.x);
+            SchedN S{P_HB, (const bf16_t*)(wl + W_FI), D, 22, 128, G, bx};
+            Epi4 E{P_ACT, (const LAS float*)(lds + RS_OFF), 2048 * (bx & 7)};
             pg8::gemm_phase<Epi4, SchedN>(lds, D, S, E);
             }
             SEAM(pb + 5);
         }
         if (PHON(7) && IN(pb + 6)) { for (int rep_ = 0; rep_ < (PROBE_REP == pb + 6 ? 2 : 1); ++rep_) {
             SchedN S{P_ACT, (const bf16_t*)(wl + W_FO), DFF, 4, 256, G, bx};
-            Epi3 E{H, rep_ == 0 ? H : (float*)(ws + 184 * MiB)};
+            Epi3 E{rep_ == 0 ? P_HB : (bf16_t*)(ws + 184 * MiB), rep_ == 0 ? (float*)(ws + WS_SSQ) : (float*)(ws + 244 * MiB)};
             pg8::gemm_phase<Epi3, SchedN>(lds, DFF, S, E);
             }
             SEAM(pb + 6);
         }
-        if (PHON(8) && IN(pb + 7)) { for (int rep_ = 0; rep_ < (PROBE_REP == pb + 7 ? 2 : 1); ++rep_) {
+        if (PHON(8) && IN(pb + 7) && l + 1 == DEPTH) {
             int lane = threadIdx.x & 63; asm volatile("" : "+v"(lane));
-            if (l + 1 < DEPTH) { for (int m = gw; m < M; m += NGW) rms_row_bf16(H + (size_t)m * D, args.in[1] + (l + 1) * D, P_XN + (size_t)m * D, lane); if (rep_ + 1 == (PROBE_REP == pb + 7 ? 2 : 1)) SEAM(pb + 7); }
-            else { for (int m = gw; m < M; m += NGW) rms_row_f32(H + (size_t)m * D, args.in[15], H + (size_t)m * D, lane); }
-        } }
+            for (int m = gw; m < M; m += NGW) final_row(P_HB + (size_t)m * D, (const float*)(ws + WS_SSQ) + (size_t)m * 16, args.in[15], H + (size_t)m * D, lane);
+        }
     }
     if (MK_LAUNCHES == 1) for (int i_ = 0; i_ < PROBE_BARS; ++i_) xcd_barrier(bar);
 #undef IN
@@ -741,6 +787,7 @@
         if (hipFuncSetAttribute((const void*)mega_fwd, hipFuncAttributeMaxDynamicSharedMemorySize, LDS_BYTES) != hipSuccess) { fprintf(stderr, "kernel_launch: hipFuncSetAttribute failed\n"); grid = -1; return; }
         if (hipOccupancyMaxActiveBlocksPerMultiprocessor(&per_cu, (const void*)mega_fwd, NTHREADS, LDS_BYTES) != hipSuccess || per_cu < 1) { fprintf(stderr, "kernel_launch: occupancy query says %d blocks per CU\n", per_cu); (void)hipGetLastError(); grid = -1; return; }
         grid = cus;
+        if (grid % 8 != 0) { fprintf(stderr, "kernel_launch: %d CUs: the unit orders assume a multiple of 8\n", grid); grid = -1; return; }
     }
     if (grid < 0) return;
     (void)hipMemsetAsync((char*)d_ws + WS_CTL, 0, CTL_ZERO_BYTES, stream);
```

After: 1.243 ms. -4.9%, faster.
